# Kernel tuning notes

Hardware: AMD Instinct MI355X
Metric: run time of the kernel (lower is better)

The kernel has to match this reference:

```python
import math
import jax
import jax.numpy as jnp
from jax import lax

D_MODEL = 1024
BATCH = 8
SEQ = 4096
DEPTH = 4

CTX_LEN = 256
GRID_W = 64
N_MIXERS = 3
N_ATTN = (DEPTH + 2) // N_MIXERS
N_FNET = (DEPTH + 1) // N_MIXERS
N_RWKV = DEPTH // N_MIXERS
NORM_EPS = 1e-6

DA_HEADS = 8
DA_HEAD_DIM = D_MODEL // DA_HEADS // 2
Q_BLOCK = 128
ROPE_BASE = 10000.0
SUBLN_EPS = 1e-5

FN_GROUPS = 8
FN_GROUP_DIM = D_MODEL // FN_GROUPS

RW_HEAD_DIM = 64
RW_HEADS = D_MODEL // RW_HEAD_DIM
RW_DECAY_RANK = 64
RW_ICLR_RANK = 64
RW_GN_EPS = 64e-5


def rms_norm(x, gain, eps=NORM_EPS):
    xf = x.astype(jnp.float32)
    y = xf * lax.rsqrt(jnp.mean(xf * xf, axis=-1, keepdims=True) + eps)
    return (y * gain.astype(jnp.float32)).astype(x.dtype)


def ada_modulation(cond, w, b):
    m = jax.nn.silu(cond) @ w + b
    return jnp.split(m, 3, axis=-1)


def axial_rope_tables(n):
    rows = n // GRID_W
    row = jnp.repeat(jnp.arange(rows), GRID_W).astype(jnp.float32)
    col = jnp.tile(jnp.arange(GRID_W), rows).astype(jnp.float32)
    axis_dim = DA_HEAD_DIM // 2
    inv_freq = ROPE_BASE ** (-jnp.arange(0, axis_dim, 2, dtype=jnp.float32) / axis_dim)
    ang = jnp.stack([row[:, None] * inv_freq, col[:, None] * inv_freq], axis=1)
    return jnp.cos(ang), jnp.sin(ang)


def apply_axial_rope(t, cos, sin):
    quarter = DA_HEAD_DIM // 4
    tf = t.astype(jnp.float32).reshape(t.shape[:-1] + (2, 2, quarter))
    t1, t2 = tf[..., 0, :], tf[..., 1, :]
    c = cos[:, None, None]
    s = sin[:, None, None]
    out = jnp.stack([t1 * c - t2 * s, t2 * c + t1 * s], axis=-2)
    return out.reshape(t.shape).astype(t.dtype)


def diff_attend(q, k, v, lam):
    s = jnp.einsum('bqhzd,bkhzd->bhzqk', q, k).astype(jnp.float32)
    p = jax.nn.softmax(s, axis=-1)
    a = p[:, :, 0] - lam * p[:, :, 1]
    return jnp.einsum('bhqk,bkhe->bqhe', a.astype(v.dtype), v)


def diff_attention(h_lat, h_ctx, cos, sin, w_in, lam_q, lam_k, subln_gain, w_out, lambda_init, need_ctx_out):
    B, N, D = h_lat.shape
    H, d = DA_HEADS, DA_HEAD_DIM
    scale = d ** -0.5

    def project(h):
        L = h.shape[1]
        q, k, v, z = jnp.split(h @ w_in, 4, axis=-1)
        return (q.reshape(B, L, H, 2, d) * scale, k.reshape(B, L, H, 2, d),
                v.reshape(B, L, H, 2 * d), z)

    q_l, k_l, v_l, z_l = project(h_lat)
    q_c, k_c, v_c, z_c = project(h_ctx)
    q_l = apply_axial_rope(q_l, cos, sin)
    k_l = apply_axial_rope(k_l, cos, sin)
    lq = lam_q.astype(jnp.float32)
    lk = lam_k.astype(jnp.float32)
    lam = jnp.exp(jnp.sum(lq[0] * lk[0])) - jnp.exp(jnp.sum(lq[1] * lk[1])) + lambda_init

    def finish(o, z):
        L = o.shape[1]
        of = o.astype(jnp.float32)
        of = of * lax.rsqrt(jnp.mean(of * of, axis=-1, keepdims=True) + SUBLN_EPS)
        of = of * subln_gain.astype(jnp.float32) * (1.0 - lambda_init)
        return (of.reshape(B, L, D).astype(z.dtype) * jax.nn.silu(z)) @ w_out

    k_all = jnp.concatenate([k_c, k_l], axis=1)
    v_all = jnp.concatenate([v_c, v_l], axis=1)
    n_blocks = N // Q_BLOCK
    q_blocks = q_l.reshape(B, n_blocks, Q_BLOCK, H, 2, d).swapaxes(0, 1)
    o_l = lax.map(lambda qb: diff_attend(qb, k_all, v_all, lam), q_blocks)
    o_l = o_l.swapaxes(0, 1).reshape(B, N, H, 2 * d)
    y_l = finish(o_l, z_l)
    y_c = finish(diff_attend(q_c, k_c, v_c, lam), z_c) if need_ctx_out else None
    return y_l, y_c


def fourier_mix(h, w_in, w_group, w_out):
    B, L, D = h.shape
    u, z = jnp.split(h @ w_in, 2, axis=-1)
    ug = u.astype(jnp.float32).reshape(B, L, FN_GROUPS, FN_GROUP_DIM)
    f = jnp.fft.fftn(ug, axes=(1, 3), norm='ortho').real.astype(h.dtype)
    y = jnp.einsum('blgc,gce->blge', f, w_group).reshape(B, L, D)
    return (y * jax.nn.silu(z)) @ w_out


def centred_shift(s):
    sp = jnp.pad(s, ((0, 0), (1, 1), (0, 0)))
    return 0.5 * (sp[:, :-2] + sp[:, 2:])


def rwkv7_features(h, w_in, mu, w0, w_up, a0, a_up, k_k, k_a):
    B, L, D = h.shape
    p = h @ w_in
    s, z = p[..., :-D], p[..., -D:]
    s = s + mu * (centred_shift(s) - s)
    r, k, v = s[..., :D], s[..., D:2 * D], s[..., 2 * D:3 * D]
    wd = s[..., 3 * D:3 * D + 2 * RW_DECAY_RANK].reshape(B, L, 2, RW_DECAY_RANK)
    ad = s[..., 3 * D + 2 * RW_DECAY_RANK:].reshape(B, L, 2, RW_ICLR_RANK)
    w_pre = (w0 + jnp.einsum('blzr,zrd->blzd', jnp.tanh(wd), w_up)).astype(jnp.float32)
    decay = jnp.exp(-jnp.exp(-jax.nn.softplus(-w_pre) - 0.5))
    a = jax.nn.sigmoid((a0 + jnp.einsum('blzr,zrd->blzd', ad, a_up)).astype(jnp.float32))
    kk = (k * k_k).astype(jnp.float32).reshape(B, L, RW_HEADS, RW_HEAD_DIM)
    kk = (kk * lax.rsqrt(jnp.sum(kk * kk, axis=-1, keepdims=True) + 1e-12)).reshape(B, L, D)
    k_dir = k.astype(jnp.float32)[:, :, None] * (1.0 + (a - 1.0) * k_a.astype(jnp.float32))
    b = kk[:, :, None] * a
    return r.astype(jnp.float32), v.astype(jnp.float32), z, decay, kk, k_dir, b


def to_scan_layout(t):
    B, L = t.shape[:2]
    t = jnp.stack([t[:, :, 0], jnp.flip(t[:, :, 1], axis=1)], axis=0)
    return t.transpose(2, 0, 1, 3).reshape(L, 2, B, RW_HEADS, RW_HEAD_DIM)


def wkv7_step(S, inp):
    r, w, k, v, a, b = inp
    sa = jnp.einsum('zbhij,zbhj->zbhi', S, a)
    S = S * w[..., None, :] + sa[..., :, None] * b[..., None, :] + v[..., :, None] * k[..., None, :]
    return S, jnp.einsum('zbhij,zbhj->zbhi', S, r)


def wkv7_bidirectional(S0, r, decay, k_dir, v, kk, b):
    both = lambda t: jnp.stack([t, t], axis=2)
    seqs = (to_scan_layout(both(r)), to_scan_layout(decay), to_scan_layout(k_dir),
            to_scan_layout(both(v)), to_scan_layout(both(-kk)), to_scan_layout(b))
    S, y = lax.scan(wkv7_step, S0, seqs)
    y = y[:, 0] + jnp.flip(y[:, 1], axis=0)
    return S, y.transpose(1, 0, 2, 3)


def rwkv7_output(y, r, k_dir, v, z, r_k, ln_w, ln_b, w_out):
    B, L = y.shape[:2]
    yc = y - jnp.mean(y, axis=-1, keepdims=True)
    yn = yc * lax.rsqrt(jnp.mean(yc * yc, axis=-1, keepdims=True) + RW_GN_EPS)
    yn = yn.reshape(B, L, D_MODEL) * ln_w.astype(jnp.float32) + ln_b.astype(jnp.float32)
    heads = lambda t: t.reshape(B, L, RW_HEADS, RW_HEAD_DIM)
    bonus = jnp.sum(heads(r * jnp.mean(k_dir, axis=2) * r_k.astype(jnp.float32)), axis=-1, keepdims=True) * heads(v)
    o = (yn + bonus.reshape(B, L, D_MODEL)).astype(z.dtype) * jax.nn.silu(z)
    return o @ w_out


def rwkv7_mix(h_lat, h_ctx, w_in, mu, w0, w_up, a0, a_up, k_k, k_a, r_k, ln_w, ln_b, w_out, need_ctx_out):
    B = h_lat.shape[0]
    r_c, v_c, z_c, dec_c, kk_c, kd_c, b_c = rwkv7_features(h_ctx, w_in, mu, w0, w_up, a0, a_up, k_k, k_a)
    r_l, v_l, z_l, dec_l, kk_l, kd_l, b_l = rwkv7_features(h_lat, w_in, mu, w0, w_up, a0, a_up, k_k, k_a)
    S0 = jnp.zeros((2, B, RW_HEADS, RW_HEAD_DIM, RW_HEAD_DIM), jnp.float32)
    S_c, y_c = wkv7_bidirectional(S0, r_c, dec_c, kd_c, v_c, kk_c, b_c)
    _, y_l = wkv7_bidirectional(S_c, r_l, dec_l, kd_l, v_l, kk_l, b_l)
    out_l = rwkv7_output(y_l, r_l, kd_l, v_l, z_l, r_k, ln_w, ln_b, w_out)
    out_c = rwkv7_output(y_c, r_c, kd_c, v_c, z_c, r_k, ln_w, ln_b, w_out) if need_ctx_out else None
    return out_l, out_c


def setup_inputs(seed: int = 0) -> dict:
    key = jax.random.key(seed)
    ks = iter(jax.random.split(key, 32))
    D = D_MODEL
    R_ALL = 2 * RW_DECAY_RANK + 2 * RW_ICLR_RANK

    def nrm(shape, scale):
        return jax.random.normal(next(ks), shape, jnp.float32) * scale

    inputs = {}
    inputs['x'] = nrm((BATCH, SEQ, D), 1.0)
    inputs['c'] = nrm((BATCH, D), 1.0)
    inputs['ctx'] = nrm((BATCH, CTX_LEN, D), 1.0)
    inputs['c_ctx'] = nrm((D,), 1.0)
    inputs['norm_gain'] = 1.0 + nrm((DEPTH, D), 0.02)
    inputs['ada_w'] = nrm((DEPTH, D, 3 * D), 0.3 * D ** -0.5)
    inputs['ada_b'] = nrm((DEPTH, 3 * D), 0.02)
    inputs['final_gain'] = 1.0 + nrm((D,), 0.02)
    inputs['da_w_in'] = nrm((N_ATTN, D, 4 * D), D ** -0.5)
    inputs['da_lam_q'] = nrm((N_ATTN, 2, DA_HEAD_DIM), 0.1)
    inputs['da_lam_k'] = nrm((N_ATTN, 2, DA_HEAD_DIM), 0.1)
    inputs['da_subln_gain'] = 1.0 + nrm((N_ATTN, 2 * DA_HEAD_DIM), 0.02)
    inputs['da_w_out'] = nrm((N_ATTN, D, D), D ** -0.5)
    inputs['fn_w_in'] = nrm((N_FNET, D, 2 * D), D ** -0.5)
    inputs['fn_w_group'] = nrm((N_FNET, FN_GROUPS, FN_GROUP_DIM, FN_GROUP_DIM), FN_GROUP_DIM ** -0.5)
    inputs['fn_w_out'] = nrm((N_FNET, D, D), D ** -0.5)
    inputs['rw_w_in'] = nrm((N_RWKV, D, 4 * D + R_ALL), D ** -0.5)
    inputs['rw_mu'] = jax.random.uniform(next(ks), (N_RWKV, 3 * D + R_ALL), jnp.float32, 0.0, 1.0)
    inputs['rw_w0'] = jax.random.uniform(next(ks), (N_RWKV, 2, D), jnp.float32, -6.5, -1.5)
    inputs['rw_w_up'] = nrm((N_RWKV, 2, RW_DECAY_RANK, D), 0.1)
    inputs['rw_a0'] = nrm((N_RWKV, 2, D), 0.1)
    inputs['rw_a_up'] = nrm((N_RWKV, 2, RW_ICLR_RANK, D), RW_ICLR_RANK ** -0.5)
    inputs['rw_k_k'] = 0.85 + nrm((N_RWKV, D), 0.02)
    inputs['rw_k_a'] = 1.0 + nrm((N_RWKV, D), 0.02)
    inputs['rw_r_k'] = nrm((N_RWKV, D), 0.1)
    inputs['rw_ln_w'] = 1.0 + nrm((N_RWKV, D), 0.02)
    inputs['rw_ln_b'] = nrm((N_RWKV, D), 0.02)
    inputs['rw_w_out'] = nrm((N_RWKV, D, D), D ** -0.5)
    return inputs


def reference(x, c, ctx, c_ctx, norm_gain, ada_w, ada_b, final_gain,
              da_w_in, da_lam_q, da_lam_k, da_subln_gain, da_w_out,
              fn_w_in, fn_w_group, fn_w_out,
              rw_w_in, rw_mu, rw_w0, rw_w_up, rw_a0, rw_a_up, rw_k_k, rw_k_a, rw_r_k,
              rw_ln_w, rw_ln_b, rw_w_out):
    cos, sin = axial_rope_tables(x.shape[1])
    x_lat, x_ctx = x, ctx
    for i in range(DEPTH):
        last = i == DEPTH - 1
        kind = i % N_MIXERS
        j = i // N_MIXERS
        sh, sc, gt = ada_modulation(c, ada_w[i], ada_b[i])
        sh_c, sc_c, gt_c = ada_modulation(c_ctx, ada_w[i], ada_b[i])
        h_lat = rms_norm(x_lat, norm_gain[i]) * (1.0 + sc[:, None, :]) + sh[:, None, :]
        h_ctx = rms_norm(x_ctx, norm_gain[i]) * (1.0 + sc_c) + sh_c
        if kind == 0:
            lambda_init = 0.8 - 0.6 * math.exp(-0.3 * i)
            y_lat, y_ctx = diff_attention(h_lat, h_ctx, cos, sin, da_w_in[j], da_lam_q[j], da_lam_k[j],
                                          da_subln_gain[j], da_w_out[j], lambda_init, not last)
        elif kind == 1:
            y_lat = fourier_mix(h_lat, fn_w_in[j], fn_w_group[j], fn_w_out[j])
            y_ctx = None if last else fourier_mix(h_ctx, fn_w_in[j], fn_w_group[j], fn_w_out[j])
        else:
            y_lat, y_ctx = rwkv7_mix(h_lat, h_ctx, rw_w_in[j], rw_mu[j], rw_w0[j], rw_w_up[j], rw_a0[j],
                                     rw_a_up[j], rw_k_k[j], rw_k_a[j], rw_r_k[j], rw_ln_w[j], rw_ln_b[j],
                                     rw_w_out[j], not last)
        x_lat = x_lat + gt[:, None, :] * y_lat
        if not last:
            x_ctx = x_ctx + gt_c * y_ctx
    return rms_norm(x_lat, final_gain)
```

## Files before the change

### kernel.hip

```cpp
#include <hip/hip_runtime.h>
#include <hip/hip_cooperative_groups.h>
#include <cstdio>
#include <cstdint>
#include <cmath>
namespace cg = cooperative_groups;

constexpr int TL = 32768, TCX = 2048, TT = TL + TCX, DM = 1024;
constexpr float QK_C2 = 0.125f * 1.4426950408889634f;
typedef float f32x2_t __attribute__((ext_vector_type(2)));
typedef __bf16 bf16x2_t __attribute__((ext_vector_type(2)));
__device__ __forceinline__ unsigned pkbf(float lo, float hi) { f32x2_t v = {lo, hi}; bf16x2_t b = __builtin_convertvector(v, bf16x2_t); return __builtin_bit_cast(unsigned, b); }
__device__ __forceinline__ float bflo(unsigned u) { return __uint_as_float(u << 16); }
__device__ __forceinline__ float bfhi(unsigned u) { return __uint_as_float(u & 0xffff0000u); }
__device__ __forceinline__ float bf1(unsigned short u) { return __uint_as_float(((unsigned)u) << 16); }
__device__ __forceinline__ float silu_f(float z) { return z / (1.f + __expf(-z)); }
__device__ __forceinline__ int opaque_tid() { int t = threadIdx.x; asm volatile("" : "+v"(t)); return t; }
namespace pg8 {
#define PG8_LAS __attribute__((address_space(3)))
typedef unsigned short bf16_t;
typedef short bf16x8 __attribute__((ext_vector_type(8)));
typedef float f32x4 __attribute__((ext_vector_type(4)));
typedef unsigned u32x4 __attribute__((ext_vector_type(4)));
constexpr int BM = 256, BK = 64, HALF = 128, HTB = HALF * BK * 2  , STAGE_BYTES = 8 * HTB, NXCD = 8, WGM = 8;

__host__ __device__ __forceinline__ int lds_byte(int r, int c) { const int st = (r >> 4) * 2 + (c >> 5), rr = r & 15, cc = c & 31, ob = rr * 64 + cc * 2; return st * 1024 + (ob ^ (((ob >> 9) & 1) << 5)); }
__host__ __device__ __forceinline__ void stage_rc(int b, int& R, int& C) { const int st = b / 1024, sb = b % 1024, swz = sb ^ (((sb >> 9) & 1) << 5); R = (st >> 1) * 16 + swz / 64; C = (st & 1) * 32 + (swz % 64) / 2; }
__host__ __device__ __forceinline__ int perm32(int rho) { const int n = rho >> 4, i = rho & 15; return 8 * (i >> 2) + 4 * n + (i & 3); }

struct Unit { int pm, pn; };
struct Gemm { const bf16_t* A; const bf16_t* Bt; int M, N, K; };

struct StaticOrder {
    int nM, nN, nwg, G, c;
    __host__ __device__ void init(int M, int N, int G_, int c_) { nM = M / BM; nN = N / BM; nwg = nM * nN; G = G_; c = c_; }
    __host__ __device__ bool next(int i, Unit& u) const {
        const long L = (long)i * G + c; if (L >= nwg) return false;
        int wgid = (int)L; { const int q = nwg / NXCD, r = nwg % NXCD, xcd = wgid % NXCD, off = wgid / NXCD; wgid = (xcd < r ? xcd * (q + 1) : r * (q + 1) + (xcd - r) * q) + off; }
        const int nig = WGM * nN, gid = wgid / nig, fm = gid * WGM, gsz = (nM - fm) < WGM ? (nM - fm) : WGM;
        u.pm = fm + ((wgid % nig) % gsz); u.pn = (wgid % nig) / gsz; return true;
    }
    __device__ __forceinline__ void a_ready(const Unit&) const {}
    __device__ __forceinline__ void done(const Unit&) const {}
};

struct EpiAttnIn {
    static constexpr bool PERM = true, AFTER_DRAIN = false;
    bf16_t* Q; bf16_t* Kb; bf16_t* V; bf16_t* Z; const float* ropeC; const float* ropeS;
    __device__ __forceinline__ void operator()(const f32x4 (&acc)[2][2][4][2], const Unit& u, int wr, int wc, int fr, int fq) const {
        const int sect = u.pn >> 2;
        bf16_t* base = sect == 0 ? Q : sect == 1 ? Kb : sect == 2 ? V : Z;
        const int colt = (u.pn & 3) * 256 + wc * 32 + 8 * fq;
        const int row0 = u.pm * BM + wr * 64 + fr;
        const bool rope = (u.pm < 128) && (sect < 2);
        const float sc = (sect == 0) ? QK_C2 : 1.f;
        const int axis = wc & 1;
#pragma unroll
        for (int ai = 0; ai < 2; ++ai)
#pragma unroll
            for (int m = 0; m < 4; ++m) {
                const int row = row0 + ai * HALF + m * 16;
                const int ntok = row & 4095;
                const int pos = axis ? (ntok & 63) : (ntok >> 6);
                bf16_t* rowp = base + (size_t)row * 1024 + colt;
#pragma unroll
                for (int bj = 0; bj < 2; ++bj) {
                    f32x4 v0 = acc[ai][bj][m][0], v1 = acc[ai][bj][m][1];
                    if (rope) {
                        const f32x4 c0 = *(const f32x4*)(ropeC + pos * 16 + 8 * (fq & 1)), c1 = *(const f32x4*)(ropeC + pos * 16 + 8 * (fq & 1) + 4);
                        const f32x4 s0 = *(const f32x4*)(ropeS + pos * 16 + 8 * (fq & 1)), s1 = *(const f32x4*)(ropeS + pos * 16 + 8 * (fq & 1) + 4);
                        f32x4 p0, p1;
#pragma unroll
                        for (int i = 0; i < 4; ++i) { p0[i] = __shfl_xor(v0[i], 32); p1[i] = __shfl_xor(v1[i], 32); }
                        if (fq < 2) { v0 = v0 * c0 - p0 * s0; v1 = v1 * c1 - p1 * s1; }
                        else        { v0 = v0 * c0 + p0 * s0; v1 = v1 * c1 + p1 * s1; }
                    }
                    v0 = v0 * sc; v1 = v1 * sc;
                    u32x4 w; w.x = pkbf(v0[0], v0[1]); w.y = pkbf(v0[2], v0[3]); w.z = pkbf(v1[0], v1[1]); w.w = pkbf(v1[2], v1[3]);
                    *(u32x4*)(rowp + bj * HALF) = w;
                }
            }
    }
};
struct EpiPlain {
    static constexpr bool PERM = true, AFTER_DRAIN = false;
    bf16_t* O; int ldc;
    __device__ __forceinline__ void operator()(const f32x4 (&acc)[2][2][4][2], const Unit& u, int wr, int wc, int fr, int fq) const {
        const int row0 = u.pm * BM + wr * 64 + fr, col0 = u.pn * BM + wc * 32 + 8 * fq;
#pragma unroll
        for (int ai = 0; ai < 2; ++ai)
#pragma unroll
            for (int m = 0; m < 4; ++m) { bf16_t* rowp = O + (size_t)(row0 + ai * HALF + m * 16) * ldc + col0;
#pragma unroll
                for (int bj = 0; bj < 2; ++bj) { const f32x4 v0 = acc[ai][bj][m][0], v1 = acc[ai][bj][m][1];
                    u32x4 w; w.x = pkbf(v0[0], v0[1]); w.y = pkbf(v0[2], v0[3]); w.z = pkbf(v1[0], v1[1]); w.w = pkbf(v1[2], v1[3]);
                    *(u32x4*)(rowp + bj * HALF) = w; } }
    }
};
struct EpiResid {
    static constexpr bool PERM = false, AFTER_DRAIN = false;
    const float* xin_lat; const float* xin_ctx; float* xout_lat; float* xout_ctx; const float* gate;
    __device__ __forceinline__ void operator()(const f32x4 (&acc)[2][2][4][2], const Unit& u, int wr, int wc, int fr, int fq) const {
        const int row0 = u.pm * BM + wr * 64 + fr, col0 = u.pn * BM + wc * 32 + 4 * fq;
#pragma unroll
        for (int ai = 0; ai < 2; ++ai)
#pragma unroll
            for (int m = 0; m < 4; ++m) {
                const int row = row0 + ai * HALF + m * 16; const bool lat = row < TL; const int r = lat ? (row >> 12) : 8;
                const float* xi = lat ? xin_lat + (size_t)row * 1024 : xin_ctx + (size_t)(row - TL) * 1024;
                float* xo = lat ? xout_lat + (size_t)row * 1024 : xout_ctx + (size_t)(row - TL) * 1024;
                const float* g = gate + r * 3072;
#pragma unroll
                for (int bj = 0; bj < 2; ++bj)
#pragma unroll
                    for (int n = 0; n < 2; ++n) { const int col = col0 + bj * HALF + n * 16;
                        const f32x4 g4 = *(const f32x4*)(g + col), x4 = *(const f32x4*)(xi + col);
                        *(f32x4*)(xo + col) = x4 + g4 * acc[ai][bj][m][n]; }
            }
    }
};
struct EpiFnT {
    static constexpr bool PERM = true, AFTER_DRAIN = false;
    bf16_t* ATL; bf16_t* ATC;
    __device__ __forceinline__ void operator()(const f32x4 (&acc)[2][2][4][2], const Unit& u, int wr, int wc, int fr, int fq) const {
        const int row0 = u.pm * BM + wr * 64 + fr, col0 = u.pn * BM + wc * 32 + 8 * fq;
#pragma unroll
        for (int ai = 0; ai < 2; ++ai)
#pragma unroll
            for (int m = 0; m < 4; ++m) { const int mp = row0 + ai * HALF + m * 16, cs = mp >> 10, n = mp & 1023;
#pragma unroll
                for (int bj = 0; bj < 2; ++bj) { const int t0 = col0 + bj * HALF; bf16_t* dst;
                    if (t0 < TL) { const int b = t0 >> 12, l = t0 & 4095; dst = ATL + ((size_t)((b * 1024 + n) * 2 + cs)) * 4096 + l; }
                    else { const int tc = t0 - TL, b = tc >> 8, l = tc & 255; dst = ATC + ((size_t)((b * 1024 + n) * 2 + cs)) * 256 + l; }
                    const f32x4 v0 = acc[ai][bj][m][0], v1 = acc[ai][bj][m][1];
                    u32x4 w; w.x = pkbf(v0[0], v0[1]); w.y = pkbf(v0[2], v0[3]); w.z = pkbf(v1[0], v1[1]); w.w = pkbf(v1[2], v1[3]);
                    *(u32x4*)dst = w; } }
    }
};
struct EpiDft {
    static constexpr bool PERM = true, AFTER_DRAIN = false;
    const bf16_t* Z; bf16_t* OG; int rowbase; int L;
    __device__ __forceinline__ void operator()(const f32x4 (&acc)[2][2][4][2], const Unit& u, int wr, int wc, int fr, int fq) const {
        const int k0 = u.pm * BM + wr * 64 + fr; const int b = u.pn >> 2; const int n0 = (u.pn & 3) * 256 + wc * 32 + 8 * fq;
#pragma unroll
        for (int ai = 0; ai < 2; ++ai)
#pragma unroll
            for (int m = 0; m < 4; ++m) { const size_t R = (size_t)(rowbase + b * L + k0 + ai * HALF + m * 16);
#pragma unroll
                for (int bj = 0; bj < 2; ++bj) { const size_t off = R * 1024 + n0 + bj * HALF;
                    const u32x4 zz = *(const u32x4*)(Z + off);
                    const f32x4 v0 = acc[ai][bj][m][0], v1 = acc[ai][bj][m][1];
                    u32x4 w;
                    w.x = pkbf(v0[0] * silu_f(bflo(zz.x)), v0[1] * silu_f(bfhi(zz.x))); w.y = pkbf(v0[2] * silu_f(bflo(zz.y)), v0[3] * silu_f(bfhi(zz.y)));
                    w.z = pkbf(v1[0] * silu_f(bflo(zz.z)), v1[1] * silu_f(bfhi(zz.z))); w.w = pkbf(v1[2] * silu_f(bflo(zz.w)), v1[3] * silu_f(bfhi(zz.w)));
                    *(u32x4*)(OG + off) = w; } }
    }
};
template <class Epi, class Sched, bool ALIGN_EPI = false, bool SP2 = false>
__device__ __forceinline__ void gemm_phase(PG8_LAS unsigned char* lds, const Gemm g, const Sched& S, const Epi& E) {
    const int tid = opaque_tid(), wid = __builtin_amdgcn_readfirstlane(tid >> 6), lane = tid & 63, wr = wid >> 2, wc = wid & 3, fr = lane & 15, fq = lane >> 4;
    const int K = g.K, nt = K / BK;
    unsigned voffA[2], voffB[2];
#pragma unroll
    for (int i = 0; i < 2; ++i) { int R, C; stage_rc(tid * 16 + i * 8192, R, C); const int Rb = Epi::PERM ? ((R & ~31) + perm32(R & 31)) : R;
        voffA[i] = (unsigned)(R * K + C) * 2u; voffB[i] = (unsigned)(Rb * K + C) * 2u; }
    const size_t kstep = (size_t)(BK * 2);
    const size_t hstep = (size_t)HALF * K * 2;
    const size_t tstep = 2 * hstep;
    const unsigned ldsw = (unsigned)wid * 1024u;
    const int aoff = lds_byte(wr * 64 + fr, fq * 8), boff = lds_byte(wc * 32 + fr, fq * 8);
#define PG8_SA(b, h) (((b) * 2 + (h)) * HTB)
#define PG8_SB(b, h) ((4 + (b) * 2 + (h)) * HTB)
#define PG8_STAGE(bufoff, gbase, voff) do { _Pragma("unroll") for (int _i = 0; _i < 2; ++_i) \
        __builtin_amdgcn_global_load_lds((const unsigned*)((const char*)(gbase) + (voff)[_i]), (PG8_LAS unsigned*)(lds + (bufoff) + ldsw + _i * 8192), 16, 0, 0); } while (0)
#define PG8_LDA(dst, b, h) do { _Pragma("unroll") for (int m = 0; m < 4; ++m) _Pragma("unroll") for (int k = 0; k < 2; ++k) dst[m][k] = *(const PG8_LAS bf16x8*)(lds + PG8_SA(b, h) + aoff + m * 2048 + k * 1024); } while (0)
#define PG8_LDB(dst, b, h) do { _Pragma("unroll") for (int n = 0; n < 2; ++n) _Pragma("unroll") for (int k = 0; k < 2; ++k) dst[n][k] = *(const PG8_LAS bf16x8*)(lds + PG8_SB(b, h) + boff + n * 2048 + k * 1024); } while (0)
#define PG8_MMA(ai, bj, At, Bt) do { __builtin_amdgcn_s_setprio(1); _Pragma("unroll") for (int m = 0; m < 4; ++m) _Pragma("unroll") for (int n = 0; n < 2; ++n) _Pragma("unroll") for (int k = 0; k < 2; ++k) \
        acc[ai][bj][m][n] = __builtin_amdgcn_mfma_f32_16x16x32_bf16(Bt[n][k], At[m][k], acc[ai][bj][m][n], 0, 0, 0); __builtin_amdgcn_s_setprio(0); } while (0)
#define PG8_WAIT_V(n) asm volatile("s_waitcnt vmcnt(" #n ")" ::: "memory")
#define PG8_WAIT_L(n) asm volatile("s_waitcnt lgkmcnt(" #n ")" ::: "memory")
#define PG8_BAR __builtin_amdgcn_s_barrier()
#define PG8_SCHED __builtin_amdgcn_sched_barrier(0)
    Unit cur, nxt; int ui = 0;
    if (!S.next(0, cur)) return;
    f32x4 acc[2][2][4][2];
#pragma unroll
    for (int a = 0; a < 2; ++a)
#pragma unroll
        for (int b = 0; b < 2; ++b)
#pragma unroll
            for (int m = 0; m < 4; ++m)
#pragma unroll
                for (int n = 0; n < 2; ++n) acc[a][b][m][n] = (f32x4){0.f, 0.f, 0.f, 0.f};
    bf16x8 At[4][2], B0[2][2], B1[2][2];
    const char* cA = (const char*)g.A + (size_t)cur.pm * tstep; const char* cB = (const char*)g.Bt + (size_t)cur.pn * tstep;
    S.a_ready(cur);
    if constexpr (SP2) {
        PG8_STAGE(PG8_SB(0, 0), cB, voffB); PG8_STAGE(PG8_SB(0, 1), cB + hstep, voffB); PG8_STAGE(PG8_SA(0, 0), cA, voffA); PG8_STAGE(PG8_SA(0, 1), cA + hstep, voffA);
        if (wr == 1) PG8_BAR;
        PG8_WAIT_V(2); PG8_BAR;
        PG8_STAGE(PG8_SB(1, 0), cB + kstep, voffB); PG8_STAGE(PG8_SA(1, 0), cA + kstep, voffA); PG8_STAGE(PG8_SB(1, 1), cB + hstep + kstep, voffB);
        PG8_WAIT_V(6); PG8_BAR;
    } else {
        PG8_STAGE(PG8_SB(0, 0), cB, voffB); PG8_STAGE(PG8_SA(0, 0), cA, voffA); PG8_STAGE(PG8_SB(0, 1), cB + hstep, voffB); PG8_STAGE(PG8_SA(0, 1), cA + hstep, voffA);
        if (wr == 1) PG8_BAR;
        PG8_WAIT_V(4); PG8_BAR;
        PG8_STAGE(PG8_SB(1, 0), cB + kstep, voffB); PG8_STAGE(PG8_SA(1, 0), cA + kstep, voffA); PG8_STAGE(PG8_SB(1, 1), cB + hstep + kstep, voffB);
        PG8_WAIT_V(6); PG8_BAR;
    }
    for (;;) {
        const bool has_next = S.next(ui + 1, nxt);
        const char* nA = has_next ? (const char*)g.A + (size_t)nxt.pm * tstep : cA; const char* nB = has_next ? (const char*)g.Bt + (size_t)nxt.pn * tstep : cB;
        for (int t = 0; t < nt; t += 2) {
            const bool last = (t == nt - 2);
            const char* a1 = cA + (size_t)(t + 1) * kstep;
            const char* a2 = last ? nA : cA + (size_t)(t + 2) * kstep; const char* b2 = last ? nB : cB + (size_t)(t + 2) * kstep;
            const char* a3 = a2 + kstep; const char* b3 = b2 + kstep;
            if (last && has_next) S.a_ready(nxt);
            if constexpr (SP2) {
            PG8_LDB(B0, 0, 0); PG8_LDB(B1, 0, 1); PG8_SCHED; PG8_LDA(At, 0, 0); PG8_STAGE(PG8_SA(1, 1), a1 + hstep, voffA);
            PG8_WAIT_V(8); PG8_WAIT_L(0); PG8_BAR; PG8_MMA(0, 0, At, B0); PG8_MMA(0, 1, At, B1); PG8_BAR; PG8_SCHED;
            PG8_LDA(At, 0, 1); PG8_STAGE(PG8_SB(0, 0), b2, voffB); PG8_STAGE(PG8_SB(0, 1), b2 + hstep, voffB); PG8_STAGE(PG8_SA(0, 0), a2, voffA);
            PG8_WAIT_V(8); PG8_WAIT_L(0); PG8_BAR; PG8_MMA(1, 0, At, B0); PG8_MMA(1, 1, At, B1); PG8_BAR; PG8_SCHED;
            PG8_LDB(B0, 1, 0); PG8_LDB(B1, 1, 1); PG8_SCHED; PG8_LDA(At, 1, 0); PG8_STAGE(PG8_SA(0, 1), a2 + hstep, voffA);
            PG8_WAIT_V(8); PG8_WAIT_L(0); PG8_BAR; PG8_MMA(0, 0, At, B0); PG8_MMA(0, 1, At, B1); PG8_BAR; PG8_SCHED;
            PG8_LDA(At, 1, 1); PG8_STAGE(PG8_SB(1, 0), b3, voffB); PG8_STAGE(PG8_SB(1, 1), b3 + hstep, voffB); PG8_STAGE(PG8_SA(1, 0), a3, voffA);
            PG8_WAIT_V(8); PG8_WAIT_L(0); PG8_BAR; PG8_MMA(1, 0, At, B0); PG8_MMA(1, 1, At, B1); PG8_BAR; PG8_SCHED;
            } else {
            PG8_LDB(B0, 0, 0); PG8_SCHED; PG8_LDA(At, 0, 0); PG8_STAGE(PG8_SA(1, 1), a1 + hstep, voffA);
            PG8_WAIT_L(8); PG8_BAR; PG8_WAIT_L(0); PG8_MMA(0, 0, At, B0); PG8_BAR; PG8_SCHED;
            PG8_LDB(B1, 0, 1); PG8_STAGE(PG8_SB(0, 0), b2, voffB);
            PG8_BAR; PG8_WAIT_L(0); PG8_MMA(0, 1, At, B1); PG8_BAR;
            PG8_LDA(At, 0, 1); PG8_STAGE(PG8_SA(0, 0), a2, voffA);
            PG8_BAR; PG8_WAIT_L(0); PG8_MMA(1, 0, At, B0); PG8_BAR; PG8_SCHED;
            PG8_STAGE(PG8_SB(0, 1), b2 + hstep, voffB);
            PG8_WAIT_V(6); PG8_BAR; PG8_MMA(1, 1, At, B1); PG8_BAR;
            PG8_LDB(B0, 1, 0); PG8_SCHED; PG8_LDA(At, 1, 0); PG8_STAGE(PG8_SA(0, 1), a2 + hstep, voffA);
            PG8_WAIT_L(8); PG8_BAR; PG8_WAIT_L(0); PG8_MMA(0, 0, At, B0); PG8_BAR; PG8_SCHED;
            PG8_LDB(B1, 1, 1); PG8_STAGE(PG8_SB(1, 0), b3, voffB);
            PG8_BAR; PG8_WAIT_L(0); PG8_MMA(0, 1, At, B1); PG8_BAR;
            PG8_LDA(At, 1, 1); PG8_STAGE(PG8_SA(1, 0), a3, voffA);
            PG8_BAR; PG8_WAIT_L(0); PG8_MMA(1, 0, At, B0); PG8_BAR; PG8_SCHED;
            PG8_STAGE(PG8_SB(1, 1), b3 + hstep, voffB);
            PG8_WAIT_V(6); PG8_BAR; PG8_MMA(1, 1, At, B1); PG8_BAR;
            }
        }
        if constexpr (ALIGN_EPI) { if (wr == 0) PG8_BAR; }
        if constexpr (!Epi::AFTER_DRAIN) { E(acc, cur, wr, wc, fr, fq); S.done(cur); }
        if (!has_next) break;
#pragma unroll
        for (int a = 0; a < 2; ++a)
#pragma unroll
            for (int b = 0; b < 2; ++b)
#pragma unroll
                for (int m = 0; m < 4; ++m)
#pragma unroll
                    for (int n = 0; n < 2; ++n) acc[a][b][m][n] = (f32x4){0.f, 0.f, 0.f, 0.f};
        cur = nxt; cA = nA; cB = nB; ++ui;
        if constexpr (ALIGN_EPI) { if (wr == 1) PG8_BAR; }
    }
    PG8_WAIT_V(0);
    if constexpr (!ALIGN_EPI) { if (wr == 0) PG8_BAR; }
    PG8_BAR;
    if constexpr (Epi::AFTER_DRAIN) { E.fused(acc, cur, wr, wc, fr, fq, lds, wid, lane); S.done(cur); }
#undef PG8_SA
#undef PG8_SB
#undef PG8_STAGE
#undef PG8_LDA
#undef PG8_LDB
#undef PG8_MMA
#undef PG8_WAIT_V
#undef PG8_WAIT_L
#undef PG8_BAR
#undef PG8_SCHED
}
}
#define LAS __attribute__((address_space(3)))
namespace att {
using bf16x8 = __attribute__((ext_vector_type(8))) short;
using s16x4 = __attribute__((ext_vector_type(4))) short;
using f32x16 = __attribute__((ext_vector_type(16))) float;
using u32x4 = __attribute__((ext_vector_type(4))) unsigned;
typedef unsigned short bf16_t;
__device__ __forceinline__ int crow(int r, int hi) { return (r & 3) + 8 * (r >> 2) + 4 * hi; }
constexpr int KSLOT = 8192, VSLOT = 16384, LDS_K = 0, LDS_V = 2 * KSLOT, LDS_WS = LDS_V + 2 * VSLOT, LDS_O1 = LDS_WS + 2048;
struct Args { const bf16_t* Q; const bf16_t* K; const bf16_t* V; const bf16_t* Z; bf16_t* O; const float* gain; float lam; float oml; int n_units; };

__device__ __forceinline__ void qkt(f32x16& p0, f32x16& p1, const LAS char* Kslot, const bf16x8* qr, int r32, int hi) {
    const f32x16 negm = f32x16{};
    const LAS char* kb = Kslot + hi * 1024 + r32 * 16;
#pragma unroll
    for (int d0 = 0; d0 < 4; ++d0) {
        const bf16x8 b0 = *(const LAS bf16x8*)(kb + d0 * 2048);
        const bf16x8 b1 = *(const LAS bf16x8*)(kb + d0 * 2048 + 512);
        if (d0 == 0) { p0 = __builtin_amdgcn_mfma_f32_32x32x16_bf16(b0, qr[0], negm, 0, 0, 0); p1 = __builtin_amdgcn_mfma_f32_32x32x16_bf16(b1, qr[0], negm, 0, 0, 0); }
        else { p0 = __builtin_amdgcn_mfma_f32_32x32x16_bf16(b0, qr[d0], p0, 0, 0, 0); p1 = __builtin_amdgcn_mfma_f32_32x32x16_bf16(b1, qr[d0], p1, 0, 0, 0); }
    }
}
__device__ __forceinline__ float rowmax(const f32x16& p0, const f32x16& p1) {
    float a = fmaxf(p0[0], p1[0]);
#pragma unroll
    for (int r = 1; r < 16; ++r) a = fmaxf(a, fmaxf(p0[r], p1[r]));
    auto rr = __builtin_amdgcn_permlane32_swap(__float_as_uint(a), __float_as_uint(a), false, false);
    return fmaxf(__uint_as_float(rr[0]), __uint_as_float(rr[1]));
}
__device__ __forceinline__ void pv(f32x16* o, int vb, bf16x8 pa0, bf16x8 pa1, bf16x8 pa2, bf16x8 pa3) {
#pragma unroll
    for (int d0 = 0; d0 < 4; ++d0) { s16x4 lo[4], hi[4];
#pragma unroll
        for (int ks = 0; ks < 4; ++ks) {
            asm volatile("ds_read_b64_tr_b16 %0,%1 offset:%c2" : "=&v"(lo[ks]) : "v"(vb), "i"(d0 * 4096 + ks * 1024) : "memory");
            asm volatile("ds_read_b64_tr_b16 %0,%1 offset:%c2" : "=&v"(hi[ks]) : "v"(vb), "i"(d0 * 4096 + ks * 1024 + 512) : "memory"); }
        asm volatile("s_waitcnt lgkmcnt(0)" ::: "memory"); __builtin_amdgcn_sched_barrier(0);
#define ATT_PK(k) (bf16x8){lo[k][0], lo[k][1], lo[k][2], lo[k][3], hi[k][0], hi[k][1], hi[k][2], hi[k][3]}
        o[d0] = __builtin_amdgcn_mfma_f32_32x32x16_bf16(pa0, ATT_PK(0), o[d0], 0, 0, 0);
        o[d0] = __builtin_amdgcn_mfma_f32_32x32x16_bf16(pa1, ATT_PK(1), o[d0], 0, 0, 0);
        o[d0] = __builtin_amdgcn_mfma_f32_32x32x16_bf16(pa2, ATT_PK(2), o[d0], 0, 0, 0);
        o[d0] = __builtin_amdgcn_mfma_f32_32x32x16_bf16(pa3, ATT_PK(3), o[d0], 0, 0, 0);
#undef ATT_PK
    }
}
__device__ __forceinline__ void attn_pass(const Args& A, int z, int b, int h, int qrow0, bool isctx, LAS char* shm, f32x16* o) {
    const int tid = opaque_tid(), lane = tid & 63, r32 = lane & 31, hi = lane >> 5; const int wid = __builtin_amdgcn_readfirstlane(tid >> 6);
    const int NT = isctx ? 4 : 68;
    LAS float* wsf = (LAS float*)(shm + LDS_WS) + wid * 64;
    const int vb0 = (int)(unsigned)(size_t)(shm + LDS_V) + ((lane >> 4) & 1) * 32 + (lane & 3) * 8 + (4 * hi + ((lane & 15) >> 2)) * 64;
    const bf16_t* Qw = A.Q + (size_t)(qrow0 + wid * 32 + r32) * 1024 + h * 128 + z * 64;
    bf16x8 qr[4];
#pragma unroll
    for (int d0 = 0; d0 < 4; ++d0) qr[d0] = *(const bf16x8*)(Qw + d0 * 16 + hi * 8);
    const bf16_t* Kh = A.K + h * 128 + z * 64 + wid * 8 + (size_t)lane * 1024;
    const int pc0 = wid, pc1 = wid + 8;
    const bf16_t* Vh0 = A.V + h * 128 + (pc0 >> 2) * 32 + (lane & 3) * 8 + (size_t)(16 * (pc0 & 3) + (lane >> 2)) * 1024;
    const bf16_t* Vh1 = A.V + h * 128 + (pc1 >> 2) * 32 + (lane & 3) * 8 + (size_t)(16 * (pc1 & 3) + (lane >> 2)) * 1024;
    const int ctxrow = TL + b * 256, latrow = b * 4096;
#define ATT_TROW(t) ((isctx || (t) < 4) ? (ctxrow + 64 * (t)) : (latrow + 64 * ((t) - 4)))
#define ATT_DMA(t, slot) do { const size_t ro_ = (size_t)ATT_TROW(t) * 1024; \
        __builtin_amdgcn_global_load_lds((const unsigned*)(Kh + ro_), (LAS unsigned*)(shm + LDS_K + (slot) * KSLOT + wid * 1024), 16, 0, 0); \
        __builtin_amdgcn_global_load_lds((const unsigned*)(Vh0 + ro_), (LAS unsigned*)(shm + LDS_V + (slot) * VSLOT + pc0 * 1024), 16, 0, 0); \
        __builtin_amdgcn_global_load_lds((const unsigned*)(Vh1 + ro_), (LAS unsigned*)(shm + LDS_V + (slot) * VSLOT + pc1 * 1024), 16, 0, 0); } while (0)
    float mhat = 0.f, l_reg = 0.f;
#pragma unroll
    for (int d = 0; d < 4; ++d) o[d] = f32x16{};
    ATT_DMA(0, 0);
#pragma unroll 1
    for (int t = 0; t < NT; ++t) {
        asm volatile("s_waitcnt vmcnt(0) lgkmcnt(0)\n\ts_barrier" ::: "memory");
        if (t + 1 < NT) ATT_DMA(t + 1, (t + 1) & 1);
        f32x16 p0, p1;
        qkt(p0, p1, shm + LDS_K + (t & 1) * KSLOT, qr, r32, hi);
        const float rm = rowmax(p0, p1);
        if (t == 0) { mhat = rm; }
        else if (__any(rm - mhat > 8.f)) {
            const float dl = fmaxf(rm - mhat, 0.f); mhat += dl;
            const float f = __builtin_amdgcn_exp2f(-dl); l_reg *= f;
            if (hi == 0) wsf[r32] = f;
            asm volatile("s_waitcnt lgkmcnt(0)" ::: "memory");
#pragma unroll
            for (int r = 0; r < 16; ++r) { const float fr_ = wsf[crow(r, hi)];
#pragma unroll
                for (int d = 0; d < 4; ++d) o[d][r] *= fr_; }
            asm volatile("s_waitcnt lgkmcnt(0)" ::: "memory");
        }
        float sacc = 0.f;
#pragma unroll
        for (int r = 0; r < 16; ++r) { p0[r] = __builtin_amdgcn_exp2f(p0[r] - mhat); p1[r] = __builtin_amdgcn_exp2f(p1[r] - mhat); sacc += p0[r] + p1[r]; }
        l_reg += sacc;
        u32x4 pw0, pw1, pw2, pw3;
        pw0 = (u32x4){pkbf(p0[0], p0[1]), pkbf(p0[2], p0[3]), pkbf(p0[4], p0[5]), pkbf(p0[6], p0[7])};
        pw1 = (u32x4){pkbf(p0[8], p0[9]), pkbf(p0[10], p0[11]), pkbf(p0[12], p0[13]), pkbf(p0[14], p0[15])};
        pw2 = (u32x4){pkbf(p1[0], p1[1]), pkbf(p1[2], p1[3]), pkbf(p1[4], p1[5]), pkbf(p1[6], p1[7])};
        pw3 = (u32x4){pkbf(p1[8], p1[9]), pkbf(p1[10], p1[11]), pkbf(p1[12], p1[13]), pkbf(p1[14], p1[15])};
        __builtin_amdgcn_sched_barrier(0);
        pv(o, vb0 + (t & 1) * VSLOT, __builtin_bit_cast(bf16x8, pw0), __builtin_bit_cast(bf16x8, pw1), __builtin_bit_cast(bf16x8, pw2), __builtin_bit_cast(bf16x8, pw3));
    }
#undef ATT_DMA
#undef ATT_TROW
    { auto rr = __builtin_amdgcn_permlane32_swap(__float_as_uint(l_reg), __float_as_uint(l_reg), false, false); l_reg = __uint_as_float(rr[0]) + __uint_as_float(rr[1]); }
    asm volatile("s_waitcnt lgkmcnt(0)" ::: "memory");
    if (hi == 0) wsf[32 + r32] = l_reg;
    asm volatile("s_waitcnt lgkmcnt(0)" ::: "memory");
#pragma unroll
    for (int r = 0; r < 16; ++r) { const float rl = 1.0f / wsf[32 + crow(r, hi)];
#pragma unroll
        for (int d = 0; d < 4; ++d) o[d][r] *= rl; }
    asm volatile("s_waitcnt lgkmcnt(0)" ::: "memory");
}
__device__ __forceinline__ void attn_unit(const Args& A, int b, int h, int qb, bool isctx, LAS char* shm) {
    const int tid = opaque_tid(), lane = tid & 63, r32 = lane & 31, hi = lane >> 5; const int wid = __builtin_amdgcn_readfirstlane(tid >> 6);
    const int qrow0 = isctx ? (TL + b * 256) : (b * 4096 + qb * 256);
    f32x16 o[4];
    LAS unsigned* o1s = (LAS unsigned*)(shm + LDS_O1) + wid * 2048 + lane;
    attn_pass(A, 0, b, h, qrow0, isctx, shm, o);
#pragma unroll
    for (int d = 0; d < 4; ++d)
#pragma unroll
        for (int r = 0; r < 16; r += 2) o1s[(d * 8 + (r >> 1)) * 64] = pkbf(o[d][r], o[d][r + 1]);
    asm volatile("s_waitcnt lgkmcnt(0)" ::: "memory");
    attn_pass(A, 1, b, h, qrow0, isctx, shm, o);
    float ss[16];
#pragma unroll
    for (int r = 0; r < 16; r += 2) { float s0 = 0.f, s1 = 0.f;
#pragma unroll
        for (int d = 0; d < 4; ++d) { const unsigned pk = o1s[(d * 8 + (r >> 1)) * 64];
            const float v0 = bflo(pk) - A.lam * o[d][r], v1 = bfhi(pk) - A.lam * o[d][r + 1]; o[d][r] = v0; o[d][r + 1] = v1; s0 += v0 * v0; s1 += v1 * v1; }
        ss[r] = s0; ss[r + 1] = s1; }
#pragma unroll
    for (int msk = 1; msk < 32; msk <<= 1)
#pragma unroll
        for (int r = 0; r < 16; ++r) ss[r] += __shfl_xor(ss[r], msk);
    float gn[4];
#pragma unroll
    for (int d = 0; d < 4; ++d) gn[d] = A.gain[d * 32 + r32] * A.oml;
#pragma unroll
    for (int r = 0; r < 16; ++r) {
        const float rstd = rsqrtf(ss[r] * (1.0f / 128.0f) + 1e-5f);
        const size_t off = (size_t)(qrow0 + wid * 32 + crow(r, hi)) * 1024 + h * 128 + r32;
#pragma unroll
        for (int d = 0; d < 4; ++d) { const float zv = bf1(A.Z[off + d * 32]); const float v = o[d][r] * rstd * gn[d] * silu_f(zv);
            A.O[off + d * 32] = (bf16_t)(pkbf(v, 0.f) & 0xffffu); }
        asm volatile("" ::: "memory");
    }
}
__device__ __forceinline__ void attn_phase(const Args& A, LAS char* shm, int G, int bid) {
#pragma unroll 1
    for (int u = bid; u < A.n_units; u += G) {
        const bool isctx = u >= 1024; const int bh = isctx ? (u - 1024) : (u >> 4); const int qb = isctx ? 0 : (u & 15);
        attn_unit(A, bh >> 3, bh & 7, qb, isctx, shm);
        asm volatile("s_waitcnt vmcnt(0) lgkmcnt(0)\n\ts_barrier" ::: "memory");
    }
}
}
typedef unsigned short bf16_t;
typedef float f32x4 __attribute__((ext_vector_type(4)));
typedef unsigned u32x4 __attribute__((ext_vector_type(4)));
typedef unsigned u32x2 __attribute__((ext_vector_type(2)));
constexpr size_t MiB = 1u << 20;
constexpr size_t WS_MOD = 1 * MiB, WS_ROPE = 1 * MiB + 512 * 1024, WS_BZ = 2 * MiB;
constexpr size_t WS_WDAIN = 9 * MiB, WS_WDAOUT = 25 * MiB, WS_WFNT = 29 * MiB, WS_WFNZ = 33 * MiB, WS_WFNOUT = 35 * MiB, WS_WRWIN = 37 * MiB, WS_WRWOUT = 46 * MiB;
constexpr size_t WS_XC = 48 * MiB, WS_HB = 56 * MiB, WS_BIG = 124 * MiB;
constexpr size_t WS_Q = WS_BIG, WS_K = WS_BIG + 68 * MiB, WS_V = WS_BIG + 136 * MiB, WS_Z = WS_BIG + 204 * MiB;
constexpr size_t WS_ATL = WS_BIG, WS_ATC = WS_BIG + 128 * MiB, WS_ZB = WS_BIG + 136 * MiB, WS_DFTL = 396 * MiB, WS_DFTC = 460 * MiB;
constexpr size_t WS_P = WS_BIG, WS_Y1 = 413 * MiB, WS_END = 482 * MiB;
constexpr int RWN = 4352;
constexpr int LDS_BYTES = 147456;

struct Params { const float* in[28]; float* out; unsigned char* ws; };

__device__ __forceinline__ float wave_sum(float v) {
#pragma unroll
    for (int o = 1; o < 64; o <<= 1) v += __shfl_xor(v, o);
    return v;
}
__device__ __forceinline__ void tr_item(const float* W, int ldw, int N, bf16_t* WT, int ldt, LAS float* scr, int item, int lane) {
    const int nblk = N / 32, kb = item / nblk, nb = item % nblk, k0 = 64 * kb, n0 = 32 * nb;
#pragma unroll 8
    for (int i = 0; i < 32; ++i) { const int kk = 2 * i + (lane >> 5); scr[kk * 33 + (lane & 31)] = W[(size_t)(k0 + kk) * ldw + n0 + (lane & 31)]; }
    asm volatile("s_waitcnt lgkmcnt(0)" ::: "memory");
    const int c = lane & 7;
#pragma unroll
    for (int j = 0; j < 4; ++j) { const int n = (lane >> 3) + 8 * j; const LAS float* s = scr + (8 * c) * 33 + n;
        u32x4 o; o.x = pkbf(s[0 * 33], s[1 * 33]); o.y = pkbf(s[2 * 33], s[3 * 33]); o.z = pkbf(s[4 * 33], s[5 * 33]); o.w = pkbf(s[6 * 33], s[7 * 33]);
        *(u32x4*)(WT + (size_t)(n0 + n) * ldt + k0 + 8 * c) = o; }
    asm volatile("s_waitcnt lgkmcnt(0)" ::: "memory");
}
__device__ __forceinline__ void prologue(const Params& p, LAS char* lds, int G, int bid) {
    const int tid = opaque_tid(), lane = tid & 63, wid = tid >> 6;
    unsigned char* ws = p.ws;
    {
        LAS float* scr = (LAS float*)(lds + wid * 8448);
        const int gw = bid * 8 + wid, NGW = G * 8;
        for (int it = gw; it < 8832; it += NGW) {
            int r = it;
            if (r < 2048) { tr_item(p.in[8], 4096, 4096, (bf16_t*)(ws + WS_WDAIN), 1024, scr, r, lane); continue; } r -= 2048;
            if (r < 2048) { tr_item(p.in[8] + (size_t)1024 * 4096, 4096, 4096, (bf16_t*)(ws + WS_WDAIN + 8 * MiB), 1024, scr, r, lane); continue; } r -= 2048;
            if (r < 512) { tr_item(p.in[12], 1024, 1024, (bf16_t*)(ws + WS_WDAOUT), 1024, scr, r, lane); continue; } r -= 512;
            if (r < 512) { tr_item(p.in[12] + (size_t)1024 * 1024, 1024, 1024, (bf16_t*)(ws + WS_WDAOUT + 2 * MiB), 1024, scr, r, lane); continue; } r -= 512;
            if (r < 512) { tr_item(p.in[13] + 1024, 2048, 1024, (bf16_t*)(ws + WS_WFNZ), 1024, scr, r, lane); continue; } r -= 512;
            if (r < 512) { tr_item(p.in[15], 1024, 1024, (bf16_t*)(ws + WS_WFNOUT), 1024, scr, r, lane); continue; } r -= 512;
            if (r < 2176) { tr_item(p.in[16], RWN, RWN, (bf16_t*)(ws + WS_WRWIN), 1024, scr, r, lane); continue; } r -= 2176;
            tr_item(p.in[27], 1024, 1024, (bf16_t*)(ws + WS_WRWOUT), 1024, scr, r, lane);
        }
    }
    __syncthreads();
    for (int it = bid; it < 256; it += G) {
        const int g = it >> 5, cs = (it >> 4) & 1, kq = it & 15;
        LAS float* Wcs = (LAS float*)lds; LAS float* win = (LAS float*)(lds + 65536); LAS float* tab = (LAS float*)(lds + 65536 + 33024);
        if (tid < 128) { float s, c; sincospif((float)tid / 64.f, &s, &c); tab[tid] = (cs ? s : c) * 0.08838834764831845f; }
        __syncthreads();
        {
            const int e = tid & 127, cq = tid >> 7; float acc[32];
#pragma unroll
            for (int i = 0; i < 32; ++i) acc[i] = 0.f;
            const float* Wg = p.in[14] + (size_t)g * 128 * 128;
            for (int m = 0; m < 128; ++m) { const float wg = Wg[m * 128 + e];
#pragma unroll
                for (int i = 0; i < 32; ++i) acc[i] += tab[(m * (cq + 4 * i)) & 127] * wg; }
#pragma unroll
            for (int i = 0; i < 32; ++i) Wcs[(cq + 4 * i) * 128 + e] = acc[i];
        }
#pragma unroll
        for (int i = 0; i < 16; ++i) { const int idx = tid + 512 * i, kin = idx >> 7, c = idx & 127; win[kin * 129 + c] = p.in[13][(size_t)(kq * 64 + kin) * 2048 + g * 128 + c]; }
        __syncthreads();
        {
            const int kin = tid & 63, eg = tid >> 6; float acc[16];
#pragma unroll
            for (int i = 0; i < 16; ++i) acc[i] = 0.f;
            for (int c = 0; c < 128; ++c) { const float a = win[kin * 129 + c];
#pragma unroll
                for (int i = 0; i < 16; ++i) acc[i] += a * Wcs[c * 128 + eg * 16 + i]; }
            bf16_t* WT = (bf16_t*)(ws + WS_WFNT);
#pragma unroll
            for (int i = 0; i < 16; ++i) WT[(size_t)(cs * 1024 + g * 128 + eg * 16 + i) * 1024 + kq * 64 + kin] = (bf16_t)(pkbf(acc[i], 0.f) & 0xffffu);
        }
        __syncthreads();
    }
    {
        LAS float* tc = (LAS float*)lds; LAS float* ts = (LAS float*)(lds + 16384);
        for (int j = tid; j < 4096; j += 512) { float s, c; sincospif((float)j / 2048.f, &s, &c); tc[j] = c; ts[j] = -s; }
        __syncthreads();
        bf16_t* DL = (bf16_t*)(ws + WS_DFTL); bf16_t* DC = (bf16_t*)(ws + WS_DFTC);
        for (int k = bid; k < 4096; k += G) {
            const int l0 = tid * 8; float c8[8], s8[8];
#pragma unroll
            for (int i = 0; i < 8; ++i) { const int idx = (k * (l0 + i)) & 4095; c8[i] = tc[idx] * 0.015625f; s8[i] = ts[idx] * 0.015625f; }
            u32x4 o; o.x = pkbf(c8[0], c8[1]); o.y = pkbf(c8[2], c8[3]); o.z = pkbf(c8[4], c8[5]); o.w = pkbf(c8[6], c8[7]);
            *(u32x4*)(DL + (size_t)k * 8192 + l0) = o;
            o.x = pkbf(s8[0], s8[1]); o.y = pkbf(s8[2], s8[3]); o.z = pkbf(s8[4], s8[5]); o.w = pkbf(s8[6], s8[7]);
            *(u32x4*)(DL + (size_t)k * 8192 + 4096 + l0) = o;
        }
        for (int k = bid; k < 256; k += G) {
            if (tid < 64) { const int cs = tid >> 5, l0 = (tid & 31) * 8; float v8[8];
#pragma unroll
                for (int i = 0; i < 8; ++i) { const int idx = ((k * (l0 + i)) & 255) * 16; v8[i] = (cs ? ts[idx] : tc[idx]) * 0.0625f; }
                u32x4 o; o.x = pkbf(v8[0], v8[1]); o.y = pkbf(v8[2], v8[3]); o.z = pkbf(v8[4], v8[5]); o.w = pkbf(v8[6], v8[7]);
                *(u32x4*)(DC + (size_t)k * 512 + cs * 256 + l0) = o; }
        }
        __syncthreads();
    }
    {
        LAS float* sc = (LAS float*)lds; LAS float* red = (LAS float*)(lds + 40960);
        bool have = false;
        for (int it = bid; it < 192; it += G) {
            if (!have) { for (int idx = tid; idx < 9216; idx += 512) { const int r = idx >> 10, k = idx & 1023; const float cv = r < 8 ? p.in[1][r * 1024 + k] : p.in[3][k]; sc[idx] = cv / (1.f + __expf(-cv)); } have = true; __syncthreads(); }
            const int i = it / 48, n = (it % 48) * 64 + (tid & 63), kq = tid >> 6;
            const float* w = p.in[5] + (size_t)i * 1024 * 3072 + n;
            float acc[9];
#pragma unroll
            for (int r = 0; r < 9; ++r) acc[r] = 0.f;
            for (int k = kq * 128; k < kq * 128 + 128; ++k) { const float wv = w[(size_t)k * 3072];
#pragma unroll
                for (int r = 0; r < 9; ++r) acc[r] += sc[r * 1024 + k] * wv; }
#pragma unroll
            for (int r = 0; r < 9; ++r) red[(kq * 9 + r) * 64 + (tid & 63)] = acc[r];
            __syncthreads();
            for (int idx = tid; idx < 576; idx += 512) { const int r = idx >> 6, col = idx & 63; float s = 0.f;
#pragma unroll
                for (int q = 0; q < 8; ++q) s += red[(q * 9 + r) * 64 + col];
                const int nn = (it % 48) * 64 + col;
                ((float*)(ws + WS_MOD))[(size_t)(i * 9 + r) * 3072 + nn] = s + p.in[6][i * 3072 + nn]; }
            __syncthreads();
        }
    }
    if (bid == 0) { for (int t = tid; t < 1024; t += 512) { const int pos = t >> 4, qd = t & 15; const float inv = powf(10000.f, -(float)qd / 16.f); const float ang = (float)pos * inv;
            ((float*)(ws + WS_ROPE))[t] = cosf(ang); ((float*)(ws + WS_ROPE))[1024 + t] = sinf(ang); } }
}
__device__ __forceinline__ void ph_phase(const float* xlat, const float* xctx, const float* gain, const float* mod, bf16_t* Hb, int G, int bid) {
    const int tid_ = opaque_tid(); const int lane = tid_ & 63, wid = tid_ >> 6;
    for (int row = bid * 8 + wid; row < TT; row += G * 8) {
        const bool lat = row < TL; const float* src = lat ? xlat + (size_t)row * 1024 : xctx + (size_t)(row - TL) * 1024; const int r = lat ? (row >> 12) : 8;
        f32x4 v[4]; float ss = 0.f;
#pragma unroll
        for (int j = 0; j < 4; ++j) { v[j] = *(const f32x4*)(src + 4 * lane + 256 * j); ss += (v[j].x * v[j].x + v[j].y * v[j].y) + (v[j].z * v[j].z + v[j].w * v[j].w); }
        const float rstd = rsqrtf(wave_sum(ss) * (1.f / 1024.f) + 1e-6f);
        const float* mr = mod + r * 3072;
#pragma unroll
        for (int j = 0; j < 4; ++j) { const int col = 4 * lane + 256 * j; const f32x4 g4 = *(const f32x4*)(gain + col), sh = *(const f32x4*)(mr + col), sc = *(const f32x4*)(mr + 1024 + col);
            const f32x4 y = v[j] * rstd * g4 * (sc + 1.f) + sh; u32x2 o; o.x = pkbf(y.x, y.y); o.y = pkbf(y.z, y.w);
            *(u32x2*)(Hb + (size_t)row * 1024 + col) = o; }
    }
}
__device__ __forceinline__ void final_phase(float* x, const float* gain, int G, int bid) {
    const int tid_ = opaque_tid(); const int lane = tid_ & 63, wid = tid_ >> 6;
    for (int row = bid * 8 + wid; row < TL; row += G * 8) {
        float* src = x + (size_t)row * 1024; f32x4 v[4]; float ss = 0.f;
#pragma unroll
        for (int j = 0; j < 4; ++j) { v[j] = *(const f32x4*)(src + 4 * lane + 256 * j); ss += (v[j].x * v[j].x + v[j].y * v[j].y) + (v[j].z * v[j].z + v[j].w * v[j].w); }
        const float rstd = rsqrtf(wave_sum(ss) * (1.f / 1024.f) + 1e-6f);
#pragma unroll
        for (int j = 0; j < 4; ++j) { const int col = 4 * lane + 256 * j; const f32x4 g4 = *(const f32x4*)(gain + col); *(f32x4*)(src + col) = v[j] * rstd * g4; }
    }
}
__device__ __forceinline__ void sh8(const bf16_t* P, size_t row, int co, bool hm, bool hp, const float* mu, float* out) {
    const u32x4 z4 = {0u, 0u, 0u, 0u};
    const u32x4 c0 = *(const u32x4*)(P + row * RWN + co);
    const u32x4 cm = hm ? *(const u32x4*)(P + (row - 1) * RWN + co) : z4;
    const u32x4 cp = hp ? *(const u32x4*)(P + (row + 1) * RWN + co) : z4;
    const f32x4 m0 = *(const f32x4*)(mu + co), m1 = *(const f32x4*)(mu + co + 4);
#pragma unroll
    for (int i = 0; i < 4; ++i) {
        const float a0 = bflo(c0[i]), a1 = bfhi(c0[i]);
        const float n0 = 0.5f * (bflo(cm[i]) + bflo(cp[i])), n1 = 0.5f * (bfhi(cm[i]) + bfhi(cp[i]));
        const float mu0 = (2 * i < 4) ? m0[(2 * i) & 3] : m1[(2 * i) & 3], mu1 = (2 * i + 1 < 4) ? m0[(2 * i + 1) & 3] : m1[(2 * i + 1) & 3];
        out[2 * i] = a0 + mu0 * (n0 - a0); out[2 * i + 1] = a1 + mu1 * (n1 - a1);
    }
}
template <int CTRL> __device__ __forceinline__ float dpp_f(float v) { return __int_as_float(__builtin_amdgcn_update_dpp(0, __float_as_int(v), CTRL, 0xf, 0xf, true)); }
__device__ __forceinline__ float sum8(float v) { v += dpp_f<0xB1>(v); v += dpp_f<0x4E>(v); v += dpp_f<0x141>(v); return v; }
__device__ __forceinline__ float fast_tanh(float x) { const float e = __expf(2.f * x); return 1.f - 2.f * __builtin_amdgcn_rcpf(e + 1.f); }
__device__ __forceinline__ float fast_sigmoid(float x) { return __builtin_amdgcn_rcpf(1.f + __expf(-x)); }
struct RwArgs { const bf16_t* P; bf16_t* Y0; bf16_t* Y1; float* BZ; const float *mu, *w0, *w_up, *a0, *a_up, *k_k, *k_a, *r_k; };
__device__ __forceinline__ void rwkv_scan(const RwArgs& A, LAS char* lds, int G, int bid) {
    const int tid = opaque_tid(), lane = tid & 63; const int q = __builtin_amdgcn_readfirstlane(tid >> 6);
    LAS float* sW = (LAS float*)lds; LAS float* sA = sW + 4096; LAS float* sB = sA + 4096; LAS float* sKD = sB + 4096; LAS float* sR = sKD + 4096; LAS float* sV = sR + 4096;
    LAS float* WUP = sV + 4096; LAS float* AUP = WUP + 4096; LAS float* PP = AUP + 4096; LAS float* YP = PP + 1024;
    const int s = tid >> 3, dg = tid & 7, d0 = dg * 8;
#pragma unroll 1
    for (int chain = bid; chain < 256; chain += G) {
        const int z = chain >> 7, b = (chain >> 4) & 7, hh = chain & 15;
        __syncthreads();
        for (int idx = tid; idx < 4096; idx += 512) { const int r = idx >> 6, d = idx & 63; WUP[idx] = A.w_up[(size_t)(z * 64 + r) * 1024 + hh * 64 + d]; AUP[idx] = A.a_up[(size_t)(z * 64 + r) * 1024 + hh * 64 + d]; }
        f32x2_t S2[4];
#pragma unroll
        for (int j = 0; j < 4; ++j) S2[j] = (f32x2_t){0.f, 0.f};
        bf16_t* Yz = z ? A.Y1 : A.Y0;
#pragma unroll 1
        for (int c = 0; c < 68; ++c) {
            asm volatile("" ::: "memory");
            const int sidx = c * 64 + s; int L, n, rowbase;
            if (c < 4) { L = 256; n = z ? (255 - sidx) : sidx; rowbase = TL + b * 256; }
            else { L = 4096; const int sl = sidx - 256; n = z ? (4095 - sl) : sl; rowbase = b * 4096; }
            const size_t row = (size_t)(rowbase + n); const bool hm = n > 0, hp = n < L - 1;
            float r8[8], k8[8], v8[8], t8[8];
            sh8(A.P, row, hh * 64 + d0, hm, hp, A.mu, r8);
            sh8(A.P, row, 1024 + hh * 64 + d0, hm, hp, A.mu, k8);
            sh8(A.P, row, 2048 + hh * 64 + d0, hm, hp, A.mu, v8);
#pragma unroll
            for (int i = 0; i < 8; ++i) { sR[s * 64 + d0 + i] = r8[i]; sV[s * 64 + d0 + i] = v8[i]; }
            sh8(A.P, row, 3072 + z * 64 + d0, hm, hp, A.mu, t8);
#pragma unroll
            for (int i = 0; i < 8; ++i) sB[s * 64 + d0 + i] = fast_tanh(t8[i]);
            sh8(A.P, row, 3200 + z * 64 + d0, hm, hp, A.mu, t8);
#pragma unroll
            for (int i = 0; i < 8; ++i) sA[s * 64 + d0 + i] = t8[i];
            __syncthreads();
            float accw[8], acca[8];
#pragma unroll
            for (int i = 0; i < 8; ++i) { accw[i] = 0.f; acca[i] = 0.f; }
#pragma unroll 4
            for (int r = 0; r < 64; ++r) { const float tw = sB[s * 64 + r], ta = sA[s * 64 + r];
                const f32x4 w0v = *(const LAS f32x4*)(WUP + r * 64 + d0), w1v = *(const LAS f32x4*)(WUP + r * 64 + d0 + 4);
                const f32x4 a0v = *(const LAS f32x4*)(AUP + r * 64 + d0), a1v = *(const LAS f32x4*)(AUP + r * 64 + d0 + 4);
#pragma unroll
                for (int i = 0; i < 4; ++i) { accw[i] += tw * w0v[i]; accw[4 + i] += tw * w1v[i]; acca[i] += ta * a0v[i]; acca[4 + i] += ta * a1v[i]; } }
            __syncthreads();
            {
                const int dcol = hh * 64 + d0; float kkr[8], ssq = 0.f, bz = 0.f;
#pragma unroll
                for (int i = 0; i < 8; ++i) { kkr[i] = k8[i] * A.k_k[dcol + i]; ssq += kkr[i] * kkr[i]; }
                ssq += __shfl_xor(ssq, 1); ssq += __shfl_xor(ssq, 2); ssq += __shfl_xor(ssq, 4);
                const float rs = rsqrtf(ssq + 1e-12f);
#pragma unroll
                for (int i = 0; i < 8; ++i) {
                    const float wpre = A.w0[z * 1024 + dcol + i] + accw[i]; const float x = -wpre;
                    const float sp = fmaxf(x, 0.f) + __logf(1.f + __expf(-fabsf(x)));
                    const float w = __expf(-__expf(-sp - 0.5f));
                    const float asig = fast_sigmoid(A.a0[z * 1024 + dcol + i] + acca[i]);
                    const float kk = kkr[i] * rs; const float kd = k8[i] * (1.f + (asig - 1.f) * A.k_a[dcol + i]);
                    sW[s * 64 + d0 + i] = w; sA[s * 64 + d0 + i] = -kk; sB[s * 64 + d0 + i] = kk * asig; sKD[s * 64 + d0 + i] = kd;
                    bz += r8[i] * kd * A.r_k[dcol + i];
                }
                bz += __shfl_xor(bz, 1); bz += __shfl_xor(bz, 2); bz += __shfl_xor(bz, 4);
                if (dg == 0) A.BZ[((size_t)z * TT + row) * 16 + hh] = bz;
            }
            __syncthreads();
            {
                const int rl = lane >> 3, cg = lane & 7, irow = 8 * q + rl;
                const LAS float* bw = sW + 8 * cg; const LAS float* ba_ = sA + 8 * cg; const LAS float* bb_ = sB + 8 * cg; const LAS float* bk = sKD + 8 * cg; const LAS float* br = sR + 8 * cg;
                LAS float* bv = sV + irow;
                f32x4 w0 = *(const LAS f32x4*)(bw), w1 = *(const LAS f32x4*)(bw + 4), a0 = *(const LAS f32x4*)(ba_), a1 = *(const LAS f32x4*)(ba_ + 4);
                f32x4 b0 = *(const LAS f32x4*)(bb_), b1 = *(const LAS f32x4*)(bb_ + 4), k0 = *(const LAS f32x4*)(bk), k1 = *(const LAS f32x4*)(bk + 4);
                f32x4 r0 = *(const LAS f32x4*)(br), r1 = *(const LAS f32x4*)(br + 4); float vi = bv[0];
#pragma unroll 2
                for (int st = 0; st < 64; ++st) {
                    const int on = ((st + 1) & 63) * 64;
                    const f32x4 nw0 = *(const LAS f32x4*)(bw + on), nw1 = *(const LAS f32x4*)(bw + on + 4), na0 = *(const LAS f32x4*)(ba_ + on), na1 = *(const LAS f32x4*)(ba_ + on + 4);
                    const f32x4 nb0 = *(const LAS f32x4*)(bb_ + on), nb1 = *(const LAS f32x4*)(bb_ + on + 4), nk0 = *(const LAS f32x4*)(bk + on), nk1 = *(const LAS f32x4*)(bk + on + 4);
                    const f32x4 nr0 = *(const LAS f32x4*)(br + on), nr1 = *(const LAS f32x4*)(br + on + 4); const float nvi = bv[on];
                    f32x2_t pp2 = S2[0] * (f32x2_t){a0[0], a0[1]};
                    pp2 = S2[1] * (f32x2_t){a0[2], a0[3]} + pp2; pp2 = S2[2] * (f32x2_t){a1[0], a1[1]} + pp2; pp2 = S2[3] * (f32x2_t){a1[2], a1[3]} + pp2;
                    const float sa = sum8(pp2.x + pp2.y);
                    const f32x2_t sa2 = {sa, sa}, v2 = {vi, vi};
                    S2[0] = S2[0] * (f32x2_t){w0[0], w0[1]} + sa2 * (f32x2_t){b0[0], b0[1]} + v2 * (f32x2_t){k0[0], k0[1]};
                    S2[1] = S2[1] * (f32x2_t){w0[2], w0[3]} + sa2 * (f32x2_t){b0[2], b0[3]} + v2 * (f32x2_t){k0[2], k0[3]};
                    S2[2] = S2[2] * (f32x2_t){w1[0], w1[1]} + sa2 * (f32x2_t){b1[0], b1[1]} + v2 * (f32x2_t){k1[0], k1[1]};
                    S2[3] = S2[3] * (f32x2_t){w1[2], w1[3]} + sa2 * (f32x2_t){b1[2], b1[3]} + v2 * (f32x2_t){k1[2], k1[3]};
                    f32x2_t y2 = S2[0] * (f32x2_t){r0[0], r0[1]};
                    y2 = S2[1] * (f32x2_t){r0[2], r0[3]} + y2; y2 = S2[2] * (f32x2_t){r1[0], r1[1]} + y2; y2 = S2[3] * (f32x2_t){r1[2], r1[3]} + y2;
                    const float yv = sum8(y2.x + y2.y);
                    if (cg == 0) bv[st * 64] = yv;
                    w0 = nw0; w1 = nw1; a0 = na0; a1 = na1; b0 = nb0; b1 = nb1; k0 = nk0; k1 = nk1; r0 = nr0; r1 = nr1; vi = nvi;
                }
            }
            __syncthreads();
            { u32x4 o; const LAS float* yr = sV + s * 64 + d0;
              o.x = pkbf(yr[0], yr[1]); o.y = pkbf(yr[2], yr[3]); o.z = pkbf(yr[4], yr[5]); o.w = pkbf(yr[6], yr[7]);
              *(u32x4*)(Yz + row * 1024 + hh * 64 + d0) = o; }
            __syncthreads();
        }
    }
}
__device__ __forceinline__ void rwkv_out(const RwArgs& A, const float* ln_w, const float* ln_b, bf16_t* OG, int G, int bid) {
    const int tid_ = opaque_tid(); const int lane = tid_ & 63, wid = tid_ >> 6; const int c0 = lane * 16, head = lane >> 2;
    for (int row = bid * 8 + wid; row < TT; row += G * 8) {
        const bool lat = row < TL; const int L = lat ? 4096 : 256; const int n = lat ? (row & 4095) : ((row - TL) & 255); const bool hm = n > 0, hp = n < L - 1;
        float y[16], vv[16];
        { const u32x4 a0 = *(const u32x4*)(A.Y0 + (size_t)row * 1024 + c0), a1 = *(const u32x4*)(A.Y0 + (size_t)row * 1024 + c0 + 8);
          const u32x4 b0 = *(const u32x4*)(A.Y1 + (size_t)row * 1024 + c0), b1 = *(const u32x4*)(A.Y1 + (size_t)row * 1024 + c0 + 8);
#pragma unroll
          for (int i = 0; i < 4; ++i) { y[2 * i] = bflo(a0[i]) + bflo(b0[i]); y[2 * i + 1] = bfhi(a0[i]) + bfhi(b0[i]); y[8 + 2 * i] = bflo(a1[i]) + bflo(b1[i]); y[8 + 2 * i + 1] = bfhi(a1[i]) + bfhi(b1[i]); } }
        float s1 = 0.f;
#pragma unroll
        for (int i = 0; i < 16; ++i) s1 += y[i];
        s1 += __shfl_xor(s1, 1); s1 += __shfl_xor(s1, 2); const float mean = s1 * (1.f / 64.f);
        float s2 = 0.f;
#pragma unroll
        for (int i = 0; i < 16; ++i) { y[i] -= mean; s2 += y[i] * y[i]; }
        s2 += __shfl_xor(s2, 1); s2 += __shfl_xor(s2, 2); const float rstd = rsqrtf(s2 * (1.f / 64.f) + 64e-5f);
        sh8(A.P, (size_t)row, 2048 + c0, hm, hp, A.mu, vv); sh8(A.P, (size_t)row, 2048 + c0 + 8, hm, hp, A.mu, vv + 8);
        const float bz = 0.5f * (A.BZ[(size_t)row * 16 + head] + A.BZ[((size_t)TT + row) * 16 + head]);
        const u32x4 z0 = *(const u32x4*)(A.P + (size_t)row * RWN + 3328 + c0), z1 = *(const u32x4*)(A.P + (size_t)row * RWN + 3328 + c0 + 8);
        float ov[16];
#pragma unroll
        for (int i = 0; i < 16; ++i) { const unsigned zw = (i < 8) ? z0[(i >> 1) & 3] : z1[(i >> 1) & 3]; const float zz = (i & 1) ? bfhi(zw) : bflo(zw);
            ov[i] = (y[i] * rstd * ln_w[c0 + i] + ln_b[c0 + i] + bz * vv[i]) * silu_f(zz); }
        u32x4 o0, o1; o0.x = pkbf(ov[0], ov[1]); o0.y = pkbf(ov[2], ov[3]); o0.z = pkbf(ov[4], ov[5]); o0.w = pkbf(ov[6], ov[7]);
        o1.x = pkbf(ov[8], ov[9]); o1.y = pkbf(ov[10], ov[11]); o1.z = pkbf(ov[12], ov[13]); o1.w = pkbf(ov[14], ov[15]);
        *(u32x4*)(OG + (size_t)row * 1024 + c0) = o0; *(u32x4*)(OG + (size_t)row * 1024 + c0 + 8) = o1;
    }
}
#ifdef SKIP_GEMM
#define GEMM_PHASE(EPI, AP, BP, MM, NN, KK, EOBJ) do { (void)EOBJ; } while (0)
#else
#define GEMM_PHASE(EPI, AP, BP, MM, NN, KK, EOBJ) do { pg8::Gemm g_{(const bf16_t*)(AP), (const bf16_t*)(BP), (MM), (NN), (KK)}; pg8::StaticOrder S_; S_.init((MM), (NN), G, bid); \
    pg8::gemm_phase<EPI, pg8::StaticOrder, true, true>((PG8_LAS unsigned char*)lds, g_, S_, EOBJ); } while (0)
#endif
#ifdef SKIP_EpiAttnIn
#define GEMM_PHASE_EpiAttnIn(EPI, AP, BP, MM, NN, KK, EOBJ) do { (void)EOBJ; } while (0)
#else
#define GEMM_PHASE_EpiAttnIn GEMM_PHASE
#endif
#ifdef SKIP_EpiFnT
#define GEMM_PHASE_EpiFnT(EPI, AP, BP, MM, NN, KK, EOBJ) do { (void)EOBJ; } while (0)
#else
#define GEMM_PHASE_EpiFnT GEMM_PHASE
#endif
#ifdef SKIP_EpiPlain
#define GEMM_PHASE_EpiPlain(EPI, AP, BP, MM, NN, KK, EOBJ) do { (void)EOBJ; } while (0)
#else
#define GEMM_PHASE_EpiPlain GEMM_PHASE
#endif
#ifdef SKIP_EpiDft
#define GEMM_PHASE_EpiDft(EPI, AP, BP, MM, NN, KK, EOBJ) do { (void)EOBJ; } while (0)
#else
#define GEMM_PHASE_EpiDft GEMM_PHASE
#endif
#ifdef SKIP_EpiResid
#define GEMM_PHASE_EpiResid(EPI, AP, BP, MM, NN, KK, EOBJ) do { (void)EOBJ; } while (0)
#else
#define GEMM_PHASE_EpiResid GEMM_PHASE
#endif
template <int layer> __device__ __forceinline__ void layer_body(const Params& p, LAS char* lds, cg::grid_group& grid, int G, int bid) {
    unsigned char* ws = p.ws;
    float* mod = (float*)(ws + WS_MOD);
    const float* ropeC = (const float*)(ws + WS_ROPE); const float* ropeS = ropeC + 1024;
    bf16_t* Hb = (bf16_t*)(ws + WS_HB);
    float* XC = (float*)(ws + WS_XC);
    const float* x_in = p.in[0]; const float* ctx_in = p.in[2];
        const float* xl = layer == 0 ? x_in : p.out; const float* xc = layer == 0 ? ctx_in : XC;
        const float* modl = mod + (size_t)layer * 9 * 3072;
        ph_phase(xl, xc, p.in[4] + layer * 1024, modl, Hb, G, bid);
        grid.sync();
        const int Mout = (layer == 3) ? TL : TT;
        const bf16_t* Wout;
        if constexpr (layer == 0 || layer == 3) {
            const int j = layer == 0 ? 0 : 1;
            pg8::EpiAttnIn E{(bf16_t*)(ws + WS_Q), (bf16_t*)(ws + WS_K), (bf16_t*)(ws + WS_V), (bf16_t*)(ws + WS_Z), ropeC, ropeS};
            GEMM_PHASE_EpiAttnIn(pg8::EpiAttnIn, Hb, ws + WS_WDAIN + (size_t)j * 8 * MiB, TT, 4096, 1024, E);
            grid.sync();
            float lam;
            { const int lane = opaque_tid() & 63; const float* lq = p.in[9] + j * 128; const float* lk = p.in[10] + j * 128;
              const float s0 = wave_sum(lq[lane] * lk[lane]), s1 = wave_sum(lq[64 + lane] * lk[64 + lane]);
              const float li = 0.8f - 0.6f * expf(-0.3f * (float)layer); lam = expf(s0) - expf(s1) + li;
              att::Args A{(const bf16_t*)(ws + WS_Q), (const bf16_t*)(ws + WS_K), (const bf16_t*)(ws + WS_V), (const bf16_t*)(ws + WS_Z), Hb, p.in[11] + j * 128, lam, 1.f - li, layer == 3 ? 1024 : 1088};
#ifndef SKIP_ATT
              att::attn_phase(A, lds, G, bid);
#endif
#ifdef PROBE_ATT2
              att::attn_phase(A, lds, G, bid);
#endif
            }
            grid.sync();
            Wout = (const bf16_t*)(ws + WS_WDAOUT + (size_t)j * 2 * MiB);
        } else if constexpr (layer == 1) {
            { pg8::EpiFnT E{(bf16_t*)(ws + WS_ATL), (bf16_t*)(ws + WS_ATC)};
              GEMM_PHASE_EpiFnT(pg8::EpiFnT, ws + WS_WFNT, Hb, 2048, TT, 1024, E); }
            { pg8::EpiPlain E{(bf16_t*)(ws + WS_ZB), 1024};
              GEMM_PHASE_EpiPlain(pg8::EpiPlain, Hb, ws + WS_WFNZ, TT, 1024, 1024, E); }
            grid.sync();
            { pg8::EpiDft E{(const bf16_t*)(ws + WS_ZB), Hb, 0, 4096};
              GEMM_PHASE_EpiDft(pg8::EpiDft, ws + WS_DFTL, ws + WS_ATL, 4096, 8192, 8192, E); }
            { pg8::EpiDft E{(const bf16_t*)(ws + WS_ZB), Hb, TL, 256};
              GEMM_PHASE_EpiDft(pg8::EpiDft, ws + WS_DFTC, ws + WS_ATC, 256, 8192, 512, E); }
            grid.sync();
            Wout = (const bf16_t*)(ws + WS_WFNOUT);
        } else {
            { pg8::EpiPlain E{(bf16_t*)(ws + WS_P), RWN};
              GEMM_PHASE_EpiPlain(pg8::EpiPlain, Hb, ws + WS_WRWIN, TT, RWN, 1024, E); }
            grid.sync();
            RwArgs A{(const bf16_t*)(ws + WS_P), Hb, (bf16_t*)(ws + WS_Y1), (float*)(ws + WS_BZ), p.in[17], p.in[18], p.in[19], p.in[20], p.in[21], p.in[22], p.in[23], p.in[24]};
#ifndef SKIP_SCAN
            rwkv_scan(A, lds, G, bid);
#endif
#ifdef PROBE_SCAN2
            rwkv_scan(A, lds, G, bid);
#endif
            grid.sync();
#ifndef SKIP_RWOUT
            rwkv_out(A, p.in[25], p.in[26], Hb, G, bid);
#endif
            grid.sync();
            Wout = (const bf16_t*)(ws + WS_WRWOUT);
        }
        { pg8::EpiResid E{xl, xc, p.out, XC, modl + 2048};
          GEMM_PHASE_EpiResid(pg8::EpiResid, Hb, Wout, Mout, 1024, 1024, E); }
        grid.sync();
    }
__global__ void __launch_bounds__(512, 2) fwd_megakernel(Params p) {
    extern __shared__ __attribute__((aligned(16))) unsigned char lds_raw[];
    LAS char* lds = (LAS char*)lds_raw;
    cg::grid_group grid = cg::this_grid();
    const int G = gridDim.x, bid = blockIdx.x;
    unsigned char* ws = p.ws;
    float* mod = (float*)(ws + WS_MOD);
    const float* ropeC = (const float*)(ws + WS_ROPE); const float* ropeS = ropeC + 1024;
    bf16_t* Hb = (bf16_t*)(ws + WS_HB);
    float* XC = (float*)(ws + WS_XC);
    const float* x_in = p.in[0]; const float* ctx_in = p.in[2];

#ifndef SKIP_PRO
    prologue(p, lds, G, bid);
#endif
#ifdef PROBE_PRO2
    __syncthreads(); prologue(p, lds, G, bid);
#endif
    grid.sync();
    layer_body<0>(p, lds, grid, G, bid);
    layer_body<1>(p, lds, grid, G, bid);
    layer_body<2>(p, lds, grid, G, bid);
    layer_body<3>(p, lds, grid, G, bid);
    final_phase(p.out, p.in[7], G, bid);
}

extern "C" void kernel_launch(void* const* d_in, const int* in_sizes, int n_in, void* d_out, int out_size, void* d_ws, size_t ws_size, hipStream_t stream) {
    static int grid = 0;
    if (grid == 0) {
        if (n_in != 28 || out_size != TL * 1024 || ws_size < WS_END) { fprintf(stderr, "kernel_launch: unexpected shapes: n_in %d out %d ws %zu\n", n_in, out_size, ws_size); grid = -1; return; }
        int dev = 0, cus = 0, per_cu = 0;
        hipGetDevice(&dev); hipDeviceGetAttribute(&cus, hipDeviceAttributeMultiprocessorCount, dev);
        if (hipFuncSetAttribute((const void*)fwd_megakernel, hipFuncAttributeMaxDynamicSharedMemorySize, LDS_BYTES) != hipSuccess) { fprintf(stderr, "kernel_launch: hipFuncSetAttribute failed\n"); grid = -1; return; }
        if (hipOccupancyMaxActiveBlocksPerMultiprocessor(&per_cu, (const void*)fwd_megakernel, 512, LDS_BYTES) != hipSuccess || per_cu < 1) { fprintf(stderr, "kernel_launch: occupancy query failed (%d)\n", per_cu); per_cu = 1; }
        (void)hipGetLastError();
        grid = cus * per_cu;
    }
    if (grid < 0) return;
    Params p{};
    for (int i = 0; i < 28; ++i) p.in[i] = (const float*)d_in[i];
    p.out = (float*)d_out; p.ws = (unsigned char*)d_ws;
    void* args[] = {&p};
    hipError_t e = hipLaunchCooperativeKernel((const void*)fwd_megakernel, dim3(grid), dim3(512), args, LDS_BYTES, stream);
    if (e != hipSuccess) fprintf(stderr, "cooperative launch failed: %s (grid %d)\n", hipGetErrorString(e), grid);
}
```

Before: 7.218 ms.

## Add hierarchical XCD barrier, pipeline attention PV, restructure RWKV scan loads

Replaces cooperative grid.sync with a two-level per-XCD atomic barrier, reset by a memset before each launch, to cut grid-wide synchronisation cost. The attention loop gains a third V buffer so half the waves run the PV matmul one tile late, overlapping it with QK^T. K fragments are batched ahead of the MFMAs, and the max is folded into the MFMA accumulator init. Attention units are remapped across XCDs and the RWKV scan is restructured with bf16 transposed weights and prefetched token-shift loads. The risks are a spin-based custom barrier with a timeout escape, more LDS use, and an extra memset launch.

```diff
diff --git a/kernel.hip b/kernel.hip
--- a/kernel.hip
+++ b/kernel.hip
@@ -13,7 +13,7 @@
 __device__ __forceinline__ float bflo(unsigned u) { return __uint_as_float(u << 16); }
 __device__ __forceinline__ float bfhi(unsigned u) { return __uint_as_float(u & 0xffff0000u); }
 __device__ __forceinline__ float bf1(unsigned short u) { return __uint_as_float(((unsigned)u) << 16); }
-__device__ __forceinline__ float silu_f(float z) { return z / (1.f + __expf(-z)); }
+__device__ __forceinline__ float silu_f(float z) { return z * __builtin_amdgcn_rcpf(1.f + __expf(-z)); }
 __device__ __forceinline__ int opaque_tid() { int t = threadIdx.x; asm volatile("" : "+v"(t)); return t; }
 namespace pg8 {
 #define PG8_LAS __attribute__((address_space(3)))
@@ -282,19 +282,18 @@
 using u32x4 = __attribute__((ext_vector_type(4))) unsigned;
 typedef unsigned short bf16_t;
 __device__ __forceinline__ int crow(int r, int hi) { return (r & 3) + 8 * (r >> 2) + 4 * hi; }
-constexpr int KSLOT = 8192, VSLOT = 16384, LDS_K = 0, LDS_V = 2 * KSLOT, LDS_WS = LDS_V + 2 * VSLOT, LDS_O1 = LDS_WS + 2048;
+constexpr int KSLOT = 8192, VSLOT = 16384, LDS_K = 0, LDS_V = 2 * KSLOT, LDS_WS = LDS_V + 3 * VSLOT, LDS_O1 = LDS_WS + 2048;
 struct Args { const bf16_t* Q; const bf16_t* K; const bf16_t* V; const bf16_t* Z; bf16_t* O; const float* gain; float lam; float oml; int n_units; };
 
-__device__ __forceinline__ void qkt(f32x16& p0, f32x16& p1, const LAS char* Kslot, const bf16x8* qr, int r32, int hi) {
-    const f32x16 negm = f32x16{};
+__device__ __forceinline__ void qkt(f32x16& p0, f32x16& p1, const LAS char* Kslot, const bf16x8* qr, const f32x16& negm, int r32, int hi) {
     const LAS char* kb = Kslot + hi * 1024 + r32 * 16;
-#pragma unroll
-    for (int d0 = 0; d0 < 4; ++d0) {
-        const bf16x8 b0 = *(const LAS bf16x8*)(kb + d0 * 2048);
-        const bf16x8 b1 = *(const LAS bf16x8*)(kb + d0 * 2048 + 512);
-        if (d0 == 0) { p0 = __builtin_amdgcn_mfma_f32_32x32x16_bf16(b0, qr[0], negm, 0, 0, 0); p1 = __builtin_amdgcn_mfma_f32_32x32x16_bf16(b1, qr[0], negm, 0, 0, 0); }
-        else { p0 = __builtin_amdgcn_mfma_f32_32x32x16_bf16(b0, qr[d0], p0, 0, 0, 0); p1 = __builtin_amdgcn_mfma_f32_32x32x16_bf16(b1, qr[d0], p1, 0, 0, 0); }
-    }
+    bf16x8 kf[8];
+#pragma unroll
+    for (int d0 = 0; d0 < 4; ++d0) { kf[2 * d0] = *(const LAS bf16x8*)(kb + d0 * 2048); kf[2 * d0 + 1] = *(const LAS bf16x8*)(kb + d0 * 2048 + 512); }
+    asm volatile("s_waitcnt lgkmcnt(0)" ::: "memory"); __builtin_amdgcn_sched_barrier(0);
+    p0 = __builtin_amdgcn_mfma_f32_32x32x16_bf16(kf[0], qr[0], negm, 0, 0, 0); p1 = __builtin_amdgcn_mfma_f32_32x32x16_bf16(kf[1], qr[0], negm, 0, 0, 0);
+#pragma unroll
+    for (int d0 = 1; d0 < 4; ++d0) { p0 = __builtin_amdgcn_mfma_f32_32x32x16_bf16(kf[2 * d0], qr[d0], p0, 0, 0, 0); p1 = __builtin_amdgcn_mfma_f32_32x32x16_bf16(kf[2 * d0 + 1], qr[d0], p1, 0, 0, 0); }
 }
 __device__ __forceinline__ float rowmax(const f32x16& p0, const f32x16& p1) {
     float a = fmaxf(p0[0], p1[0]);
@@ -303,22 +302,29 @@
     auto rr = __builtin_amdgcn_permlane32_swap(__float_as_uint(a), __float_as_uint(a), false, false);
     return fmaxf(__uint_as_float(rr[0]), __uint_as_float(rr[1]));
 }
+#define ATT_VRD(buf, d0) do { _Pragma("unroll") for (int ks = 0; ks < 4; ++ks) { \
+        asm volatile("ds_read_b64_tr_b16 %0,%1 offset:%c2" : "=&v"(lo[buf][ks]) : "v"(vb), "i"((d0) * 4096 + ks * 1024) : "memory"); \
+        asm volatile("ds_read_b64_tr_b16 %0,%1 offset:%c2" : "=&v"(hi[buf][ks]) : "v"(vb), "i"((d0) * 4096 + ks * 1024 + 512) : "memory"); } } while (0)
+#define ATT_PK(b, k) (bf16x8){lo[b][k][0], lo[b][k][1], lo[b][k][2], lo[b][k][3], hi[b][k][0], hi[b][k][1], hi[b][k][2], hi[b][k][3]}
+#define ATT_MM2(da, db) do { \
+        o[da] = __builtin_amdgcn_mfma_f32_32x32x16_bf16(pa0, ATT_PK(0, 0), o[da], 0, 0, 0); o[db] = __builtin_amdgcn_mfma_f32_32x32x16_bf16(pa0, ATT_PK(1, 0), o[db], 0, 0, 0); \
+        o[da] = __builtin_amdgcn_mfma_f32_32x32x16_bf16(pa1, ATT_PK(0, 1), o[da], 0, 0, 0); o[db] = __builtin_amdgcn_mfma_f32_32x32x16_bf16(pa1, ATT_PK(1, 1), o[db], 0, 0, 0); \
+        o[da] = __builtin_amdgcn_mfma_f32_32x32x16_bf16(pa2, ATT_PK(0, 2), o[da], 0, 0, 0); o[db] = __builtin_amdgcn_mfma_f32_32x32x16_bf16(pa2, ATT_PK(1, 2), o[db], 0, 0, 0); \
+        o[da] = __builtin_amdgcn_mfma_f32_32x32x16_bf16(pa3, ATT_PK(0, 3), o[da], 0, 0, 0); o[db] = __builtin_amdgcn_mfma_f32_32x32x16_bf16(pa3, ATT_PK(1, 3), o[db], 0, 0, 0); } while (0)
 __device__ __forceinline__ void pv(f32x16* o, int vb, bf16x8 pa0, bf16x8 pa1, bf16x8 pa2, bf16x8 pa3) {
-#pragma unroll
-    for (int d0 = 0; d0 < 4; ++d0) { s16x4 lo[4], hi[4];
-#pragma unroll
-        for (int ks = 0; ks < 4; ++ks) {
-            asm volatile("ds_read_b64_tr_b16 %0,%1 offset:%c2" : "=&v"(lo[ks]) : "v"(vb), "i"(d0 * 4096 + ks * 1024) : "memory");
-            asm volatile("ds_read_b64_tr_b16 %0,%1 offset:%c2" : "=&v"(hi[ks]) : "v"(vb), "i"(d0 * 4096 + ks * 1024 + 512) : "memory"); }
-        asm volatile("s_waitcnt lgkmcnt(0)" ::: "memory"); __builtin_amdgcn_sched_barrier(0);
-#define ATT_PK(k) (bf16x8){lo[k][0], lo[k][1], lo[k][2], lo[k][3], hi[k][0], hi[k][1], hi[k][2], hi[k][3]}
-        o[d0] = __builtin_amdgcn_mfma_f32_32x32x16_bf16(pa0, ATT_PK(0), o[d0], 0, 0, 0);
-        o[d0] = __builtin_amdgcn_mfma_f32_32x32x16_bf16(pa1, ATT_PK(1), o[d0], 0, 0, 0);
-        o[d0] = __builtin_amdgcn_mfma_f32_32x32x16_bf16(pa2, ATT_PK(2), o[d0], 0, 0, 0);
-        o[d0] = __builtin_amdgcn_mfma_f32_32x32x16_bf16(pa3, ATT_PK(3), o[d0], 0, 0, 0);
+    s16x4 lo[2][4], hi[2][4];
+    ATT_VRD(0, 0);
+    ATT_VRD(1, 1);
+    asm volatile("s_waitcnt lgkmcnt(0)" ::: "memory"); __builtin_amdgcn_sched_barrier(0);
+    ATT_MM2(0, 1); __builtin_amdgcn_sched_barrier(0);
+    ATT_VRD(0, 2);
+    ATT_VRD(1, 3);
+    asm volatile("s_waitcnt lgkmcnt(0)" ::: "memory"); __builtin_amdgcn_sched_barrier(0);
+    ATT_MM2(2, 3);
+}
+#undef ATT_MM2
+#undef ATT_VRD
 #undef ATT_PK
-    }
-}
 __device__ __forceinline__ void attn_pass(const Args& A, int z, int b, int h, int qrow0, bool isctx, LAS char* shm, f32x16* o) {
     const int tid = opaque_tid(), lane = tid & 63, r32 = lane & 31, hi = lane >> 5; const int wid = __builtin_amdgcn_readfirstlane(tid >> 6);
     const int NT = isctx ? 4 : 68;
@@ -334,45 +340,58 @@
     const bf16_t* Vh1 = A.V + h * 128 + (pc1 >> 2) * 32 + (lane & 3) * 8 + (size_t)(16 * (pc1 & 3) + (lane >> 2)) * 1024;
     const int ctxrow = TL + b * 256, latrow = b * 4096;
 #define ATT_TROW(t) ((isctx || (t) < 4) ? (ctxrow + 64 * (t)) : (latrow + 64 * ((t) - 4)))
-#define ATT_DMA(t, slot) do { const size_t ro_ = (size_t)ATT_TROW(t) * 1024; \
+#define ATT_DMA(t, slot, vslot) do { const size_t ro_ = (size_t)ATT_TROW(t) * 1024; \
         __builtin_amdgcn_global_load_lds((const unsigned*)(Kh + ro_), (LAS unsigned*)(shm + LDS_K + (slot) * KSLOT + wid * 1024), 16, 0, 0); \
-        __builtin_amdgcn_global_load_lds((const unsigned*)(Vh0 + ro_), (LAS unsigned*)(shm + LDS_V + (slot) * VSLOT + pc0 * 1024), 16, 0, 0); \
-        __builtin_amdgcn_global_load_lds((const unsigned*)(Vh1 + ro_), (LAS unsigned*)(shm + LDS_V + (slot) * VSLOT + pc1 * 1024), 16, 0, 0); } while (0)
+        __builtin_amdgcn_global_load_lds((const unsigned*)(Vh0 + ro_), (LAS unsigned*)(shm + LDS_V + (vslot) * VSLOT + pc0 * 1024), 16, 0, 0); \
+        __builtin_amdgcn_global_load_lds((const unsigned*)(Vh1 + ro_), (LAS unsigned*)(shm + LDS_V + (vslot) * VSLOT + pc1 * 1024), 16, 0, 0); } while (0)
     float mhat = 0.f, l_reg = 0.f;
+    f32x16 negm = f32x16{};
 #pragma unroll
     for (int d = 0; d < 4; ++d) o[d] = f32x16{};
-    ATT_DMA(0, 0);
+    const bool pathB = wid >= 4;
+    u32x4 pw0 = {0u, 0u, 0u, 0u}, pw1 = pw0, pw2 = pw0, pw3 = pw0;
+    int vs_cur = 0, vs_prev = 2;
+    ATT_DMA(0, 0, 0);
 #pragma unroll 1
-    for (int t = 0; t < NT; ++t) {
+    for (int t = 0; t <= NT; ++t) {
         asm volatile("s_waitcnt vmcnt(0) lgkmcnt(0)\n\ts_barrier" ::: "memory");
-        if (t + 1 < NT) ATT_DMA(t + 1, (t + 1) & 1);
-        f32x16 p0, p1;
-        qkt(p0, p1, shm + LDS_K + (t & 1) * KSLOT, qr, r32, hi);
-        const float rm = rowmax(p0, p1);
-        if (t == 0) { mhat = rm; }
-        else if (__any(rm - mhat > 8.f)) {
-            const float dl = fmaxf(rm - mhat, 0.f); mhat += dl;
-            const float f = __builtin_amdgcn_exp2f(-dl); l_reg *= f;
-            if (hi == 0) wsf[r32] = f;
-            asm volatile("s_waitcnt lgkmcnt(0)" ::: "memory");
-#pragma unroll
-            for (int r = 0; r < 16; ++r) { const float fr_ = wsf[crow(r, hi)];
-#pragma unroll
-                for (int d = 0; d < 4; ++d) o[d][r] *= fr_; }
-            asm volatile("s_waitcnt lgkmcnt(0)" ::: "memory");
+        const int vs_next = (vs_cur == 2) ? 0 : vs_cur + 1;
+        if (t + 1 < NT) ATT_DMA(t + 1, (t + 1) & 1, vs_next);
+        if (pathB && t > 0) pv(o, vb0 + vs_prev * VSLOT, __builtin_bit_cast(bf16x8, pw0), __builtin_bit_cast(bf16x8, pw1), __builtin_bit_cast(bf16x8, pw2), __builtin_bit_cast(bf16x8, pw3));
+        if (t < NT) {
+            f32x16 p0, p1;
+            qkt(p0, p1, shm + LDS_K + (t & 1) * KSLOT, qr, negm, r32, hi);
+            const float rm = rowmax(p0, p1);
+            if (t == 0 || __any(rm > 8.f)) {
+                const float dl = (t == 0) ? rm : fmaxf(rm, 0.f); mhat += dl;
+#pragma unroll
+                for (int r = 0; r < 16; ++r) { p0[r] -= dl; p1[r] -= dl; negm[r] = -mhat; }
+                if (t > 0) {
+                    const float f = __builtin_amdgcn_exp2f(-dl); l_reg *= f;
+                    if (hi == 0) wsf[r32] = f;
+                    asm volatile("s_waitcnt lgkmcnt(0)" ::: "memory");
+#pragma unroll
+                    for (int r = 0; r < 16; ++r) { const float fr_ = wsf[crow(r, hi)];
+#pragma unroll
+                        for (int d = 0; d < 4; ++d) o[d][r] *= fr_; }
+                    asm volatile("s_waitcnt lgkmcnt(0)" ::: "memory");
+                }
+            }
+            f32x2_t sacc = {0.f, 0.f};
+#pragma unroll
+            for (int r = 0; r < 16; r += 2) { p0[r] = __builtin_amdgcn_exp2f(p0[r]); p0[r + 1] = __builtin_amdgcn_exp2f(p0[r + 1]); p1[r] = __builtin_amdgcn_exp2f(p1[r]); p1[r + 1] = __builtin_amdgcn_exp2f(p1[r + 1]);
+                sacc += (f32x2_t){p0[r], p0[r + 1]}; sacc += (f32x2_t){p1[r], p1[r + 1]}; }
+            l_reg += sacc.x + sacc.y;
+            pw0 = (u32x4){pkbf(p0[0], p0[1]), pkbf(p0[2], p0[3]), pkbf(p0[4], p0[5]), pkbf(p0[6], p0[7])};
+            pw1 = (u32x4){pkbf(p0[8], p0[9]), pkbf(p0[10], p0[11]), pkbf(p0[12], p0[13]), pkbf(p0[14], p0[15])};
+            pw2 = (u32x4){pkbf(p1[0], p1[1]), pkbf(p1[2], p1[3]), pkbf(p1[4], p1[5]), pkbf(p1[6], p1[7])};
+            pw3 = (u32x4){pkbf(p1[8], p1[9]), pkbf(p1[10], p1[11]), pkbf(p1[12], p1[13]), pkbf(p1[14], p1[15])};
+            __builtin_amdgcn_sched_barrier(0);
+            if (!pathB) pv(o, vb0 + vs_cur * VSLOT, __builtin_bit_cast(bf16x8, pw0), __builtin_bit_cast(bf16x8, pw1), __builtin_bit_cast(bf16x8, pw2), __builtin_bit_cast(bf16x8, pw3));
         }
-        float sacc = 0.f;
-#pragma unroll
-        for (int r = 0; r < 16; ++r) { p0[r] = __builtin_amdgcn_exp2f(p0[r] - mhat); p1[r] = __builtin_amdgcn_exp2f(p1[r] - mhat); sacc += p0[r] + p1[r]; }
-        l_reg += sacc;
-        u32x4 pw0, pw1, pw2, pw3;
-        pw0 = (u32x4){pkbf(p0[0], p0[1]), pkbf(p0[2], p0[3]), pkbf(p0[4], p0[5]), pkbf(p0[6], p0[7])};
-        pw1 = (u32x4){pkbf(p0[8], p0[9]), pkbf(p0[10], p0[11]), pkbf(p0[12], p0[13]), pkbf(p0[14], p0[15])};
-        pw2 = (u32x4){pkbf(p1[0], p1[1]), pkbf(p1[2], p1[3]), pkbf(p1[4], p1[5]), pkbf(p1[6], p1[7])};
-        pw3 = (u32x4){pkbf(p1[8], p1[9]), pkbf(p1[10], p1[11]), pkbf(p1[12], p1[13]), pkbf(p1[14], p1[15])};
-        __builtin_amdgcn_sched_barrier(0);
-        pv(o, vb0 + (t & 1) * VSLOT, __builtin_bit_cast(bf16x8, pw0), __builtin_bit_cast(bf16x8, pw1), __builtin_bit_cast(bf16x8, pw2), __builtin_bit_cast(bf16x8, pw3));
-    }
+        vs_prev = vs_cur; vs_cur = vs_next;
+    }
+    asm volatile("s_waitcnt lgkmcnt(0)\n\ts_barrier" ::: "memory");
 #undef ATT_DMA
 #undef ATT_TROW
     { auto rr = __builtin_amdgcn_permlane32_swap(__float_as_uint(l_reg), __float_as_uint(l_reg), false, false); l_reg = __uint_as_float(rr[0]) + __uint_as_float(rr[1]); }
@@ -422,8 +441,9 @@
     }
 }
 __device__ __forceinline__ void attn_phase(const Args& A, LAS char* shm, int G, int bid) {
+    const int vcu = (G % 8 == 0) ? (bid % 8) * (G / 8) + bid / 8 : bid;
 #pragma unroll 1
-    for (int u = bid; u < A.n_units; u += G) {
+    for (int u = vcu; u < A.n_units; u += G) {
         const bool isctx = u >= 1024; const int bh = isctx ? (u - 1024) : (u >> 4); const int qb = isctx ? 0 : (u & 15);
         attn_unit(A, bh >> 3, bh & 7, qb, isctx, shm);
         asm volatile("s_waitcnt vmcnt(0) lgkmcnt(0)\n\ts_barrier" ::: "memory");
@@ -435,7 +455,7 @@
 typedef unsigned u32x4 __attribute__((ext_vector_type(4)));
 typedef unsigned u32x2 __attribute__((ext_vector_type(2)));
 constexpr size_t MiB = 1u << 20;
-constexpr size_t WS_MOD = 1 * MiB, WS_ROPE = 1 * MiB + 512 * 1024, WS_BZ = 2 * MiB;
+constexpr size_t WS_CTL = 0, WS_MOD = 1 * MiB, WS_ROPE = 1 * MiB + 512 * 1024, WS_BZ = 2 * MiB;
 constexpr size_t WS_WDAIN = 9 * MiB, WS_WDAOUT = 25 * MiB, WS_WFNT = 29 * MiB, WS_WFNZ = 33 * MiB, WS_WFNOUT = 35 * MiB, WS_WRWIN = 37 * MiB, WS_WRWOUT = 46 * MiB;
 constexpr size_t WS_XC = 48 * MiB, WS_HB = 56 * MiB, WS_BIG = 124 * MiB;
 constexpr size_t WS_Q = WS_BIG, WS_K = WS_BIG + 68 * MiB, WS_V = WS_BIG + 136 * MiB, WS_Z = WS_BIG + 204 * MiB;
@@ -609,70 +629,112 @@
 __device__ __forceinline__ float fast_tanh(float x) { const float e = __expf(2.f * x); return 1.f - 2.f * __builtin_amdgcn_rcpf(e + 1.f); }
 __device__ __forceinline__ float fast_sigmoid(float x) { return __builtin_amdgcn_rcpf(1.f + __expf(-x)); }
 struct RwArgs { const bf16_t* P; bf16_t* Y0; bf16_t* Y1; float* BZ; const float *mu, *w0, *w_up, *a0, *a_up, *k_k, *k_a, *r_k; };
+struct Raw3 { u32x4 c0, cm, cp; };
+__device__ __forceinline__ Raw3 ld3(const bf16_t* P, size_t row, int co, bool hm, bool hp) {
+    const u32x4 z4 = {0u, 0u, 0u, 0u}; Raw3 r;
+    r.c0 = *(const u32x4*)(P + row * RWN + co);
+    r.cm = hm ? *(const u32x4*)(P + (row - 1) * RWN + co) : z4;
+    r.cp = hp ? *(const u32x4*)(P + (row + 1) * RWN + co) : z4;
+    return r;
+}
+__device__ __forceinline__ void shift8(const Raw3& R, const float* mu, int co, float* out) {
+    const f32x4 m0 = *(const f32x4*)(mu + co), m1 = *(const f32x4*)(mu + co + 4);
+#pragma unroll
+    for (int i = 0; i < 4; ++i) {
+        const float a0 = bflo(R.c0[i]), a1 = bfhi(R.c0[i]);
+        const float n0 = 0.5f * (bflo(R.cm[i]) + bflo(R.cp[i])), n1 = 0.5f * (bfhi(R.cm[i]) + bfhi(R.cp[i]));
+        const float mu0 = (2 * i < 4) ? m0[(2 * i) & 3] : m1[(2 * i) & 3], mu1 = (2 * i + 1 < 4) ? m0[(2 * i + 1) & 3] : m1[(2 * i + 1) & 3];
+        out[2 * i] = a0 + mu0 * (n0 - a0); out[2 * i + 1] = a1 + mu1 * (n1 - a1);
+    }
+}
 __device__ __forceinline__ void rwkv_scan(const RwArgs& A, LAS char* lds, int G, int bid) {
+    typedef short bfx8 __attribute__((ext_vector_type(8)));
     const int tid = opaque_tid(), lane = tid & 63; const int q = __builtin_amdgcn_readfirstlane(tid >> 6);
     LAS float* sW = (LAS float*)lds; LAS float* sA = sW + 4096; LAS float* sB = sA + 4096; LAS float* sKD = sB + 4096; LAS float* sR = sKD + 4096; LAS float* sV = sR + 4096;
-    LAS float* WUP = sV + 4096; LAS float* AUP = WUP + 4096; LAS float* PP = AUP + 4096; LAS float* YP = PP + 1024;
+    LAS bf16_t* WUPt = (LAS bf16_t*)(sV + 4096); LAS bf16_t* AUPt = WUPt + 64 * 72;
+    LAS bf16_t* T1 = (LAS bf16_t*)sW; LAS bf16_t* T2 = (LAS bf16_t*)sKD;
     const int s = tid >> 3, dg = tid & 7, d0 = dg * 8;
 #pragma unroll 1
     for (int chain = bid; chain < 256; chain += G) {
         const int z = chain >> 7, b = (chain >> 4) & 7, hh = chain & 15;
         __syncthreads();
-        for (int idx = tid; idx < 4096; idx += 512) { const int r = idx >> 6, d = idx & 63; WUP[idx] = A.w_up[(size_t)(z * 64 + r) * 1024 + hh * 64 + d]; AUP[idx] = A.a_up[(size_t)(z * 64 + r) * 1024 + hh * 64 + d]; }
+        for (int idx = tid; idx < 4096; idx += 512) { const int r = idx >> 6, d = idx & 63;
+            WUPt[d * 72 + r] = (bf16_t)(pkbf(A.w_up[(size_t)(z * 64 + r) * 1024 + hh * 64 + d], 0.f) & 0xffffu);
+            AUPt[d * 72 + r] = (bf16_t)(pkbf(A.a_up[(size_t)(z * 64 + r) * 1024 + hh * 64 + d], 0.f) & 0xffffu); }
         f32x2_t S2[4];
 #pragma unroll
         for (int j = 0; j < 4; ++j) S2[j] = (f32x2_t){0.f, 0.f};
         bf16_t* Yz = z ? A.Y1 : A.Y0;
+        const int c_r = hh * 64 + d0, c_k = 1024 + hh * 64 + d0, c_v = 2048 + hh * 64 + d0, c_wd = 3072 + z * 64 + d0, c_ad = 3200 + z * 64 + d0;
+#define RW_ROWOF(c, rowv, hmv, hpv) do { const int sidx_ = (c) * 64 + s; int L_, n_, rb_; \
+            if ((c) < 4) { L_ = 256; n_ = z ? (255 - sidx_) : sidx_; rb_ = TL + b * 256; } else { L_ = 4096; const int sl_ = sidx_ - 256; n_ = z ? (4095 - sl_) : sl_; rb_ = b * 4096; } \
+            rowv = (size_t)(rb_ + n_); hmv = n_ > 0; hpv = n_ < L_ - 1; } while (0)
+        size_t row; bool hm, hp;
+        RW_ROWOF(0, row, hm, hp);
+        Raw3 Rr = ld3(A.P, row, c_r, hm, hp), Rk = ld3(A.P, row, c_k, hm, hp), Rv = ld3(A.P, row, c_v, hm, hp), Rw = ld3(A.P, row, c_wd, hm, hp), Ra = ld3(A.P, row, c_ad, hm, hp);
 #pragma unroll 1
         for (int c = 0; c < 68; ++c) {
             asm volatile("" ::: "memory");
-            const int sidx = c * 64 + s; int L, n, rowbase;
-            if (c < 4) { L = 256; n = z ? (255 - sidx) : sidx; rowbase = TL + b * 256; }
-            else { L = 4096; const int sl = sidx - 256; n = z ? (4095 - sl) : sl; rowbase = b * 4096; }
-            const size_t row = (size_t)(rowbase + n); const bool hm = n > 0, hp = n < L - 1;
-            float r8[8], k8[8], v8[8], t8[8];
-            sh8(A.P, row, hh * 64 + d0, hm, hp, A.mu, r8);
-            sh8(A.P, row, 1024 + hh * 64 + d0, hm, hp, A.mu, k8);
-            sh8(A.P, row, 2048 + hh * 64 + d0, hm, hp, A.mu, v8);
-#pragma unroll
-            for (int i = 0; i < 8; ++i) { sR[s * 64 + d0 + i] = r8[i]; sV[s * 64 + d0 + i] = v8[i]; }
-            sh8(A.P, row, 3072 + z * 64 + d0, hm, hp, A.mu, t8);
-#pragma unroll
-            for (int i = 0; i < 8; ++i) sB[s * 64 + d0 + i] = fast_tanh(t8[i]);
-            sh8(A.P, row, 3200 + z * 64 + d0, hm, hp, A.mu, t8);
-#pragma unroll
-            for (int i = 0; i < 8; ++i) sA[s * 64 + d0 + i] = t8[i];
+            const size_t crow_ = row;
+            {
+                float r8[8], k8[8], v8[8], t8[8];
+                shift8(Rr, A.mu, c_r, r8); shift8(Rk, A.mu, c_k, k8); shift8(Rv, A.mu, c_v, v8);
+                *(LAS f32x4*)(sR + s * 64 + d0) = (f32x4){r8[0], r8[1], r8[2], r8[3]}; *(LAS f32x4*)(sR + s * 64 + d0 + 4) = (f32x4){r8[4], r8[5], r8[6], r8[7]};
+                *(LAS f32x4*)(sV + s * 64 + d0) = (f32x4){v8[0], v8[1], v8[2], v8[3]}; *(LAS f32x4*)(sV + s * 64 + d0 + 4) = (f32x4){v8[4], v8[5], v8[6], v8[7]};
+                *(LAS f32x4*)(sB + s * 64 + d0) = (f32x4){k8[0], k8[1], k8[2], k8[3]}; *(LAS f32x4*)(sB + s * 64 + d0 + 4) = (f32x4){k8[4], k8[5], k8[6], k8[7]};
+                float kkr[8], ssq = 0.f;
+                const f32x4 kk0 = *(const f32x4*)(A.k_k + hh * 64 + d0), kk1 = *(const f32x4*)(A.k_k + hh * 64 + d0 + 4);
+#pragma unroll
+                for (int i = 0; i < 8; ++i) { kkr[i] = k8[i] * (i < 4 ? kk0[i & 3] : kk1[i & 3]); ssq += kkr[i] * kkr[i]; }
+                ssq = sum8(ssq);
+                const float rs = -rsqrtf(ssq + 1e-12f);
+                *(LAS f32x4*)(sA + s * 64 + d0) = (f32x4){kkr[0] * rs, kkr[1] * rs, kkr[2] * rs, kkr[3] * rs}; *(LAS f32x4*)(sA + s * 64 + d0 + 4) = (f32x4){kkr[4] * rs, kkr[5] * rs, kkr[6] * rs, kkr[7] * rs};
+                shift8(Rw, A.mu, c_wd, t8);
+                { u32x4 o; o.x = pkbf(fast_tanh(t8[0]), fast_tanh(t8[1])); o.y = pkbf(fast_tanh(t8[2]), fast_tanh(t8[3])); o.z = pkbf(fast_tanh(t8[4]), fast_tanh(t8[5])); o.w = pkbf(fast_tanh(t8[6]), fast_tanh(t8[7]));
+                  *(LAS u32x4*)(T1 + s * 72 + d0) = o; }
+                shift8(Ra, A.mu, c_ad, t8);
+                { u32x4 o; o.x = pkbf(t8[0], t8[1]); o.y = pkbf(t8[2], t8[3]); o.z = pkbf(t8[4], t8[5]); o.w = pkbf(t8[6], t8[7]);
+                  *(LAS u32x4*)(T2 + s * 72 + d0) = o; }
+            }
+            if (c + 1 < 68) { RW_ROWOF(c + 1, row, hm, hp);
+                Rr = ld3(A.P, row, c_r, hm, hp); Rk = ld3(A.P, row, c_k, hm, hp); Rv = ld3(A.P, row, c_v, hm, hp); Rw = ld3(A.P, row, c_wd, hm, hp); Ra = ld3(A.P, row, c_ad, hm, hp); }
             __syncthreads();
-            float accw[8], acca[8];
-#pragma unroll
-            for (int i = 0; i < 8; ++i) { accw[i] = 0.f; acca[i] = 0.f; }
-#pragma unroll 4
-            for (int r = 0; r < 64; ++r) { const float tw = sB[s * 64 + r], ta = sA[s * 64 + r];
-                const f32x4 w0v = *(const LAS f32x4*)(WUP + r * 64 + d0), w1v = *(const LAS f32x4*)(WUP + r * 64 + d0 + 4);
-                const f32x4 a0v = *(const LAS f32x4*)(AUP + r * 64 + d0), a1v = *(const LAS f32x4*)(AUP + r * 64 + d0 + 4);
-#pragma unroll
-                for (int i = 0; i < 4; ++i) { accw[i] += tw * w0v[i]; accw[4 + i] += tw * w1v[i]; acca[i] += ta * a0v[i]; acca[4 + i] += ta * a1v[i]; } }
+            const int mt = q & 3, nh = q >> 2, fr = lane & 15, fq = lane >> 4;
+            f32x4 accw[2], acca[2];
+            {
+                bfx8 aw[2], aa[2];
+#pragma unroll
+                for (int kk = 0; kk < 2; ++kk) { aw[kk] = *(const LAS bfx8*)(T1 + (16 * mt + fr) * 72 + kk * 32 + fq * 8); aa[kk] = *(const LAS bfx8*)(T2 + (16 * mt + fr) * 72 + kk * 32 + fq * 8); }
+#pragma unroll
+                for (int nt = 0; nt < 2; ++nt) { accw[nt] = (f32x4){0.f, 0.f, 0.f, 0.f}; acca[nt] = (f32x4){0.f, 0.f, 0.f, 0.f};
+#pragma unroll
+                    for (int kk = 0; kk < 2; ++kk) {
+                        const bfx8 bw = *(const LAS bfx8*)(WUPt + (32 * nh + 16 * nt + fr) * 72 + kk * 32 + fq * 8), ba = *(const LAS bfx8*)(AUPt + (32 * nh + 16 * nt + fr) * 72 + kk * 32 + fq * 8);
+                        accw[nt] = __builtin_amdgcn_mfma_f32_16x16x32_bf16(aw[kk], bw, accw[nt], 0, 0, 0);
+                        acca[nt] = __builtin_amdgcn_mfma_f32_16x16x32_bf16(aa[kk], ba, acca[nt], 0, 0, 0); } }
+            }
+            __syncthreads();
+#pragma unroll
+            for (int nt = 0; nt < 2; ++nt) { const int d = 32 * nh + 16 * nt + fr, dcol = hh * 64 + d;
+                const float w0d = A.w0[z * 1024 + dcol], a0d = A.a0[z * 1024 + dcol], kad = A.k_a[dcol];
+#pragma unroll
+                for (int j = 0; j < 4; ++j) { const int idx = (16 * mt + 4 * fq + j) * 64 + d;
+                    const float x = -(w0d + accw[nt][j]);
+                    const float sp = fmaxf(x, 0.f) + __logf(1.f + __expf(-fabsf(x)));
+                    const float w = __expf(-__expf(-sp - 0.5f));
+                    const float asig = fast_sigmoid(a0d + acca[nt][j]);
+                    const float nkk = sA[idx], kraw = sB[idx];
+                    sW[idx] = w; sB[idx] = -nkk * asig; sKD[idx] = kraw * (1.f + (asig - 1.f) * kad); } }
             __syncthreads();
             {
-                const int dcol = hh * 64 + d0; float kkr[8], ssq = 0.f, bz = 0.f;
-#pragma unroll
-                for (int i = 0; i < 8; ++i) { kkr[i] = k8[i] * A.k_k[dcol + i]; ssq += kkr[i] * kkr[i]; }
-                ssq += __shfl_xor(ssq, 1); ssq += __shfl_xor(ssq, 2); ssq += __shfl_xor(ssq, 4);
-                const float rs = rsqrtf(ssq + 1e-12f);
-#pragma unroll
-                for (int i = 0; i < 8; ++i) {
-                    const float wpre = A.w0[z * 1024 + dcol + i] + accw[i]; const float x = -wpre;
-                    const float sp = fmaxf(x, 0.f) + __logf(1.f + __expf(-fabsf(x)));
-                    const float w = __expf(-__expf(-sp - 0.5f));
-                    const float asig = fast_sigmoid(A.a0[z * 1024 + dcol + i] + acca[i]);
-                    const float kk = kkr[i] * rs; const float kd = k8[i] * (1.f + (asig - 1.f) * A.k_a[dcol + i]);
-                    sW[s * 64 + d0 + i] = w; sA[s * 64 + d0 + i] = -kk; sB[s * 64 + d0 + i] = kk * asig; sKD[s * 64 + d0 + i] = kd;
-                    bz += r8[i] * kd * A.r_k[dcol + i];
-                }
-                bz += __shfl_xor(bz, 1); bz += __shfl_xor(bz, 2); bz += __shfl_xor(bz, 4);
-                if (dg == 0) A.BZ[((size_t)z * TT + row) * 16 + hh] = bz;
+                const f32x4 ra = *(const LAS f32x4*)(sR + s * 64 + d0), rb = *(const LAS f32x4*)(sR + s * 64 + d0 + 4), ka = *(const LAS f32x4*)(sKD + s * 64 + d0), kb = *(const LAS f32x4*)(sKD + s * 64 + d0 + 4);
+                const f32x4 q0 = *(const f32x4*)(A.r_k + hh * 64 + d0), q1 = *(const f32x4*)(A.r_k + hh * 64 + d0 + 4);
+                float bz = 0.f;
+#pragma unroll
+                for (int i = 0; i < 4; ++i) { bz += ra[i] * ka[i] * q0[i]; bz += rb[i] * kb[i] * q1[i]; }
+                bz = sum8(bz);
+                if (dg == 0) A.BZ[((size_t)z * TT + crow_) * 16 + hh] = bz;
             }
-            __syncthreads();
             {
                 const int rl = lane >> 3, cg = lane & 7, irow = 8 * q + rl;
                 const LAS float* bw = sW + 8 * cg; const LAS float* ba_ = sA + 8 * cg; const LAS float* bb_ = sB + 8 * cg; const LAS float* bk = sKD + 8 * cg; const LAS float* br = sR + 8 * cg;
@@ -704,9 +766,10 @@
             __syncthreads();
             { u32x4 o; const LAS float* yr = sV + s * 64 + d0;
               o.x = pkbf(yr[0], yr[1]); o.y = pkbf(yr[2], yr[3]); o.z = pkbf(yr[4], yr[5]); o.w = pkbf(yr[6], yr[7]);
-              *(u32x4*)(Yz + row * 1024 + hh * 64 + d0) = o; }
+              *(u32x4*)(Yz + crow_ * 1024 + hh * 64 + d0) = o; }
             __syncthreads();
         }
+#undef RW_ROWOF
     }
 }
 __device__ __forceinline__ void rwkv_out(const RwArgs& A, const float* ln_w, const float* ln_b, bf16_t* OG, int G, int bid) {
@@ -769,7 +832,76 @@
 #else
 #define GEMM_PHASE_EpiResid GEMM_PHASE
 #endif
-template <int layer> __device__ __forceinline__ void layer_body(const Params& p, LAS char* lds, cg::grid_group& grid, int G, int bid) {
+#define XB_TMO      128
+#define XB_XCNT(j)  (256  + 64 * (j))
+#define XB_XSUB(j)  (1280 + 64 * (j))
+#define XB_XGEN(j)  (2304 + 64 * (j))
+#define XB_TOP      3328
+#define XB_TOPGEN   3392
+#define XCD_BAR_WORDS 3456
+#define XB_SPIN_CAP (1u << 18)
+
+__device__ __forceinline__ unsigned xb_ld(unsigned* p)              { return __hip_atomic_load(p, __ATOMIC_RELAXED, __HIP_MEMORY_SCOPE_AGENT); }
+__device__ __forceinline__ unsigned xb_add(unsigned* p, unsigned v) { return __hip_atomic_fetch_add(p, v, __ATOMIC_RELAXED, __HIP_MEMORY_SCOPE_AGENT); }
+__device__ __forceinline__ unsigned xb_xcc_id() { return (unsigned)__builtin_amdgcn_s_getreg((3 << 11) | 20) & 0xFu; }
+#define XB_SPIN(cond, bar) do { unsigned _sp = 0; while (cond) { __builtin_amdgcn_s_sleep(1); \
+    if ((++_sp & 255u) == 0u) { if (xb_ld(&(bar)[XB_TMO])) break; if (_sp > XB_SPIN_CAP) { atomicAdd(&(bar)[XB_TMO], 1u); break; } } } } while (0)
+
+struct XcdBarrier {
+    unsigned* bar; unsigned x;
+    volatile LAS unsigned* st;
+};
+
+__device__ __forceinline__ XcdBarrier xcd_barrier_post(unsigned* bar, volatile LAS unsigned* st) {
+    XcdBarrier b; b.bar = bar; b.x = xb_xcc_id(); b.st = st;
+    if (threadIdx.x == 0) (void)xb_add(&bar[XB_XCNT(b.x)], 1u);
+    return b;
+}
+__device__ __forceinline__ void xcd_barrier_complete(unsigned* bar, unsigned x, unsigned& nloc, unsigned& nx) {
+    const unsigned G = gridDim.x * gridDim.y * gridDim.z;
+    unsigned sum, cnt, mine, sp = 0u;
+    for (;;) {
+        sum = 0u; cnt = 0u; mine = 0u;
+#pragma unroll
+        for (unsigned j = 0; j < 16; ++j) { const unsigned c = xb_ld(&bar[XB_XCNT(j)]); sum += c; cnt += (c > 0u) ? 1u : 0u; mine = (j == x) ? c : mine; }
+        if (sum == G) break;
+        __builtin_amdgcn_s_sleep(1);
+        if ((++sp & 255u) == 0u) { if (xb_ld(&bar[XB_TMO])) break; if (sp > XB_SPIN_CAP) { atomicAdd(&bar[XB_TMO], 1u); break; } }
+    }
+    nloc = mine > 0u ? mine : 1u; nx = cnt > 0u ? cnt : 1u;
+}
+
+__device__ __forceinline__ void xcd_barrier(const XcdBarrier& b) {
+    asm volatile("s_waitcnt vmcnt(0)" ::: "memory");
+    __syncthreads();
+    if (threadIdx.x == 0) {
+        unsigned* bar = b.bar;
+        __builtin_amdgcn_s_waitcnt(0);
+        unsigned nloc = b.st[0], nx = b.st[1];
+        if (nloc == 0u) { xcd_barrier_complete(bar, b.x, nloc, nx); b.st[0] = nloc; b.st[1] = nx; }
+        const unsigned old = xb_add(&bar[XB_XSUB(b.x)], 1u);
+        const unsigned gen = old / nloc;
+        if (old + 1u == (gen + 1u) * nloc) {
+            __builtin_amdgcn_fence(__ATOMIC_RELEASE, "agent");
+            asm volatile("s_waitcnt vmcnt(0)" ::: "memory");
+            const unsigned og = xb_add(&bar[XB_TOP], 1u);
+            const unsigned tg = og / nx;
+            if (og + 1u == (tg + 1u) * nx) xb_add(&bar[XB_TOPGEN], 1u);
+            else XB_SPIN(xb_ld(&bar[XB_TOPGEN]) == tg, bar);
+            __builtin_amdgcn_fence(__ATOMIC_ACQUIRE, "agent");
+            xb_add(&bar[XB_XGEN(b.x)], 1u);
+            asm volatile("s_waitcnt vmcnt(0)" ::: "memory");
+        } else {
+            XB_SPIN(xb_ld(&bar[XB_XGEN(b.x)]) == gen, bar);
+            __builtin_amdgcn_fence(__ATOMIC_ACQUIRE, "agent");
+            asm volatile("s_waitcnt vmcnt(0)" ::: "memory");
+        }
+    }
+    __syncthreads();
+}
+
+#define GRID_SYNC() xcd_barrier(xbar)
+template <int layer> __device__ __forceinline__ void layer_body(const Params& p, LAS char* lds, const XcdBarrier& xbar, int G, int bid) {
     unsigned char* ws = p.ws;
     float* mod = (float*)(ws + WS_MOD);
     const float* ropeC = (const float*)(ws + WS_ROPE); const float* ropeS = ropeC + 1024;
@@ -779,14 +911,14 @@
         const float* xl = layer == 0 ? x_in : p.out; const float* xc = layer == 0 ? ctx_in : XC;
         const float* modl = mod + (size_t)layer * 9 * 3072;
         ph_phase(xl, xc, p.in[4] + layer * 1024, modl, Hb, G, bid);
-        grid.sync();
+        GRID_SYNC();
         const int Mout = (layer == 3) ? TL : TT;
         const bf16_t* Wout;
         if constexpr (layer == 0 || layer == 3) {
             const int j = layer == 0 ? 0 : 1;
             pg8::EpiAttnIn E{(bf16_t*)(ws + WS_Q), (bf16_t*)(ws + WS_K), (bf16_t*)(ws + WS_V), (bf16_t*)(ws + WS_Z), ropeC, ropeS};
             GEMM_PHASE_EpiAttnIn(pg8::EpiAttnIn, Hb, ws + WS_WDAIN + (size_t)j * 8 * MiB, TT, 4096, 1024, E);
-            grid.sync();
+            GRID_SYNC();
             float lam;
             { const int lane = opaque_tid() & 63; const float* lq = p.in[9] + j * 128; const float* lk = p.in[10] + j * 128;
               const float s0 = wave_sum(lq[lane] * lk[lane]), s1 = wave_sum(lq[64 + lane] * lk[64 + lane]);
@@ -799,24 +931,24 @@
               att::attn_phase(A, lds, G, bid);
 #endif
             }
-            grid.sync();
+            GRID_SYNC();
             Wout = (const bf16_t*)(ws + WS_WDAOUT + (size_t)j * 2 * MiB);
         } else if constexpr (layer == 1) {
             { pg8::EpiFnT E{(bf16_t*)(ws + WS_ATL), (bf16_t*)(ws + WS_ATC)};
               GEMM_PHASE_EpiFnT(pg8::EpiFnT, ws + WS_WFNT, Hb, 2048, TT, 1024, E); }
             { pg8::EpiPlain E{(bf16_t*)(ws + WS_ZB), 1024};
               GEMM_PHASE_EpiPlain(pg8::EpiPlain, Hb, ws + WS_WFNZ, TT, 1024, 1024, E); }
-            grid.sync();
+            GRID_SYNC();
             { pg8::EpiDft E{(const bf16_t*)(ws + WS_ZB), Hb, 0, 4096};
               GEMM_PHASE_EpiDft(pg8::EpiDft, ws + WS_DFTL, ws + WS_ATL, 4096, 8192, 8192, E); }
             { pg8::EpiDft E{(const bf16_t*)(ws + WS_ZB), Hb, TL, 256};
               GEMM_PHASE_EpiDft(pg8::EpiDft, ws + WS_DFTC, ws + WS_ATC, 256, 8192, 512, E); }
-            grid.sync();
+            GRID_SYNC();
             Wout = (const bf16_t*)(ws + WS_WFNOUT);
         } else {
             { pg8::EpiPlain E{(bf16_t*)(ws + WS_P), RWN};
               GEMM_PHASE_EpiPlain(pg8::EpiPlain, Hb, ws + WS_WRWIN, TT, RWN, 1024, E); }
-            grid.sync();
+            GRID_SYNC();
             RwArgs A{(const bf16_t*)(ws + WS_P), Hb, (bf16_t*)(ws + WS_Y1), (float*)(ws + WS_BZ), p.in[17], p.in[18], p.in[19], p.in[20], p.in[21], p.in[22], p.in[23], p.in[24]};
 #ifndef SKIP_SCAN
             rwkv_scan(A, lds, G, bid);
@@ -824,28 +956,26 @@
 #ifdef PROBE_SCAN2
             rwkv_scan(A, lds, G, bid);
 #endif
-            grid.sync();
+            GRID_SYNC();
 #ifndef SKIP_RWOUT
             rwkv_out(A, p.in[25], p.in[26], Hb, G, bid);
 #endif
-            grid.sync();
+            GRID_SYNC();
             Wout = (const bf16_t*)(ws + WS_WRWOUT);
         }
         { pg8::EpiResid E{xl, xc, p.out, XC, modl + 2048};
           GEMM_PHASE_EpiResid(pg8::EpiResid, Hb, Wout, Mout, 1024, 1024, E); }
-        grid.sync();
+        GRID_SYNC();
     }
 __global__ void __launch_bounds__(512, 2) fwd_megakernel(Params p) {
     extern __shared__ __attribute__((aligned(16))) unsigned char lds_raw[];
     LAS char* lds = (LAS char*)lds_raw;
     cg::grid_group grid = cg::this_grid();
     const int G = gridDim.x, bid = blockIdx.x;
-    unsigned char* ws = p.ws;
-    float* mod = (float*)(ws + WS_MOD);
-    const float* ropeC = (const float*)(ws + WS_ROPE); const float* ropeS = ropeC + 1024;
-    bf16_t* Hb = (bf16_t*)(ws + WS_HB);
-    float* XC = (float*)(ws + WS_XC);
-    const float* x_in = p.in[0]; const float* ctx_in = p.in[2];
+    volatile LAS unsigned* xst = (volatile LAS unsigned*)(lds + LDS_BYTES - 256);
+    if (threadIdx.x < 2) xst[threadIdx.x] = 0u;
+    __syncthreads();
+    const XcdBarrier xbar = xcd_barrier_post((unsigned*)(p.ws + WS_CTL), xst);
 
 #ifndef SKIP_PRO
     prologue(p, lds, G, bid);
@@ -854,10 +984,10 @@
     __syncthreads(); prologue(p, lds, G, bid);
 #endif
     grid.sync();
-    layer_body<0>(p, lds, grid, G, bid);
-    layer_body<1>(p, lds, grid, G, bid);
-    layer_body<2>(p, lds, grid, G, bid);
-    layer_body<3>(p, lds, grid, G, bid);
+    layer_body<0>(p, lds, xbar, G, bid);
+    layer_body<1>(p, lds, xbar, G, bid);
+    layer_body<2>(p, lds, xbar, G, bid);
+    layer_body<3>(p, lds, xbar, G, bid);
     final_phase(p.out, p.in[7], G, bid);
 }
 
@@ -873,6 +1003,7 @@
         grid = cus * per_cu;
     }
     if (grid < 0) return;
+    if (hipMemsetAsync((char*)d_ws + WS_CTL, 0, 65536, stream) != hipSuccess) { fprintf(stderr, "kernel_launch: hipMemsetAsync failed\n"); return; }
     Params p{};
     for (int i = 0; i < 28; ++i) p.in[i] = (const float*)d_in[i];
     p.out = (float*)d_out; p.ws = (unsigned char*)d_ws;
```

Result: faster. 6.444 ms (-10.7%).
